# Optimization experiments

Measured on AMD Instinct MI355X. Metric: run time of the kernel, lower is better.

## Reference

```python
"""Hybrid bidirectional latent-token backbone for a diffusion / flow-matching generator (4 layers).

Each layer: adaLN-modulated RMSNorm -> one combined input projection -> three parallel token mixers
(bidirectional RG-LRU, bidirectional RWKV-7 time mixing, bidirectional S5 complex-diagonal SSM scanned
in column-major grid order) -> per-branch projection to D_MODEL, per-channel sigmoid-gated sum, one output
projection -> gated residual; then adaLN-modulated RMSNorm -> SwiGLU -> gated residual. Context tokens are an
un-noised prefix through the same weights (modulated by c_ctx); they only see context, and every latent scan
starts from the final context state of its direction.

Inputs: x (BATCH, SEQ, D_MODEL), c (BATCH, D_MODEL), ctx (BATCH, CTX_LEN, D_MODEL), c_ctx (D_MODEL,),
per-layer parameters stacked along a leading DEPTH axis.
Output: (BATCH, SEQ, D_MODEL) latent stream after the final RMSNorm.
"""
import math
import jax
import jax.numpy as jnp
from jax import lax

D_MODEL = 1024
BATCH = 1
SEQ = 16384
DEPTH = 4

GRID_W = 64
CTX_LEN = 256
N_BRANCH = 3
BRANCH_WIDTH = 512
EPS = 1e-6

LRU_WIDTH = 512
LRU_HEADS = 8
LRU_HEAD_DIM = LRU_WIDTH // LRU_HEADS
LRU_C = 8.0
CONV_W = 4
CONV_LEFT = 2
CONV_RIGHT = CONV_W - 1 - CONV_LEFT

RWKV_WIDTH = 512
RWKV_HEAD_DIM = 64
RWKV_HEADS = RWKV_WIDTH // RWKV_HEAD_DIM
DECAY_LORA = 64
ICLR_LORA = 64
GATE_LORA = 128
RWKV_IN = 3 * RWKV_WIDTH + 2 * DECAY_LORA + 2 * ICLR_LORA + GATE_LORA
RWKV_GN_EPS = 64e-5

S5_WIDTH = 512
S5_GROUP = 16
S5_GROUPS = S5_WIDTH // S5_GROUP
S5_STATE = 64

N_IN = 2 * LRU_WIDTH + RWKV_IN + S5_WIDTH + N_BRANCH * D_MODEL

FFN_HIDDEN = -(-8 * D_MODEL // (3 * 256)) * 256


def rms_norm(x, g):
    xf = x.astype(jnp.float32)
    y = xf * lax.rsqrt(jnp.mean(xf * xf, axis=-1, keepdims=True) + EPS)
    return (y * g.astype(jnp.float32)).astype(x.dtype)


def modulate(xn, shift, scale):
    return xn * (1.0 + scale) + shift


def to_col_major(t, rows):
    b, l, ch = t.shape
    return t.reshape(b, rows, GRID_W, ch).transpose(0, 2, 1, 3).reshape(b, l, ch)


def to_raster(t, rows):
    b, l, ch = t.shape
    return t.reshape(b, GRID_W, rows, ch).transpose(0, 2, 1, 3).reshape(b, l, ch)


def conv_centred(x, w, bias):
    l = x.shape[1]
    xp = jnp.pad(x, ((0, 0), (CONV_LEFT, CONV_RIGHT), (0, 0)))
    out = bias + w[0] * xp[:, 0:l]
    for j in range(1, CONV_W):
        out = out + w[j] * xp[:, j:j + l]
    return out


def _lin_combine(e1, e2):
    a1, b1 = e1
    a2, b2 = e2
    return a1 * a2, a2 * b1 + b2


def linear_scan(a, b, h0, reverse):
    j = -1 if reverse else 0
    b = b.at[:, j].add(a[:, j] * h0)
    _, h = lax.associative_scan(_lin_combine, (a, b), reverse=reverse, axis=1)
    return h, h[:, 0] if reverse else h[:, -1]


def _complex_combine(e1, e2):
    ar1, ai1, br1, bi1 = e1
    ar2, ai2, br2, bi2 = e2
    return (ar2 * ar1 - ai2 * ai1, ar2 * ai1 + ai2 * ar1,
            ar2 * br1 - ai2 * bi1 + br2, ar2 * bi1 + ai2 * br1 + bi2)


def complex_linear_scan(a_re, a_im, b_re, b_im, h0_re, h0_im, reverse):
    j = -1 if reverse else 0
    b_re = b_re.at[:, j].add(a_re[:, j] * h0_re - a_im[:, j] * h0_im)
    b_im = b_im.at[:, j].add(a_re[:, j] * h0_im + a_im[:, j] * h0_re)
    _, _, h_re, h_im = lax.associative_scan(_complex_combine, (a_re, a_im, b_re, b_im), reverse=reverse, axis=1)
    k = 0 if reverse else -1
    return h_re, h_im, h_re[:, k], h_im[:, k]


def rglru_direction(xc, w_a, b_a, w_x, b_x, lam, h0, reverse):
    b, l, _ = xc.shape
    xh = xc.reshape(b, l, LRU_HEADS, LRU_HEAD_DIM)
    gate_r = jax.nn.sigmoid(jnp.einsum('blhi,hij->blhj', xh, w_a).reshape(b, l, LRU_WIDTH) + b_a)
    gate_i = jax.nn.sigmoid(jnp.einsum('blhi,hij->blhj', xh, w_x).reshape(b, l, LRU_WIDTH) + b_x)
    log_a = -LRU_C * gate_r * jax.nn.softplus(-lam)
    a = jnp.exp(log_a)
    u = jnp.sqrt(-jnp.expm1(2.0 * log_a)) * (gate_i * xc)
    return linear_scan(a, u, h0, reverse)


def mixer_rglru(xa, ga, conv_w, conv_b, w_a, b_a, w_x, b_x, lam, h0):
    xc = conv_centred(xa, conv_w, conv_b)
    hs, fins = [], []
    for d in range(2):
        h, f = rglru_direction(xc, w_a[d], b_a[d], w_x[d], b_x[d], lam[d], h0[d], d == 1)
        hs.append(h)
        fins.append(f)
    return jax.nn.gelu(ga) * (hs[0] + hs[1]), jnp.stack(fins)


def token_shift(z, mu):
    zp = jnp.pad(z, ((0, 0), (1, 1), (0, 0)))
    return z + mu * (0.5 * (zp[:, :-2] + zp[:, 2:]) - z)


def wkv7_scan(r, w, k, v, kk, iclr, s0, reverse):
    def step(s, inp):
        r_t, w_t, k_t, v_t, kk_t, a_t = inp
        sa = jnp.einsum('bhvk,bhk->bhv', s, kk_t)
        s = (s * w_t[:, :, None, :] - sa[..., None] * (kk_t * a_t)[:, :, None, :]
             + v_t[..., None] * k_t[:, :, None, :])
        return s, jnp.einsum('bhvk,bhk->bhv', s, r_t)
    xs = tuple(jnp.moveaxis(t, 1, 0) for t in (r, w, k, v, kk, iclr))
    s_fin, y = lax.scan(step, s0, xs, reverse=reverse)
    return jnp.moveaxis(y, 0, 1), s_fin


def mixer_rwkv7(zb, mu, w0, w2, a0, a2, g2, k_k, k_a, r_k, ln_w, ln_b, s0):
    b, l, _ = zb.shape
    zb = token_shift(zb, mu)
    wdt = RWKV_WIDTH
    r, k, v, wd, ad, gd = jnp.split(
        zb, [wdt, 2 * wdt, 3 * wdt, 3 * wdt + 2 * DECAY_LORA, 3 * wdt + 2 * DECAY_LORA + 2 * ICLR_LORA], axis=-1)

    def heads(t):
        return t.reshape(b, l, RWKV_HEADS, RWKV_HEAD_DIM)

    kk = heads(k * k_k)
    kk = kk * lax.rsqrt(jnp.sum(kk * kk, axis=-1, keepdims=True) + 1e-12)
    r_h, v_h = heads(r), heads(v)
    wd = wd.reshape(b, l, 2, DECAY_LORA)
    ad = ad.reshape(b, l, 2, ICLR_LORA)
    ys, bonuses, fins = [], [], []
    for d in range(2):
        w_log = -jax.nn.softplus(-(w0[d] + jnp.tanh(wd[:, :, d]) @ w2[d])) - 0.5
        decay = jnp.exp(-jnp.exp(w_log))
        iclr = jax.nn.sigmoid(a0[d] + ad[:, :, d] @ a2[d])
        k_d = heads(k * (1.0 + (iclr - 1.0) * k_a))
        y_d, s_d = wkv7_scan(r_h, heads(decay), k_d, v_h, kk, heads(iclr), s0[d], d == 1)
        ys.append(y_d)
        bonuses.append(jnp.sum(r_h * k_d * r_k, axis=-1, keepdims=True) * v_h)
        fins.append(s_d)
    y = ys[0] + ys[1]
    mean = jnp.mean(y, axis=-1, keepdims=True)
    var = jnp.mean(jnp.square(y - mean), axis=-1, keepdims=True)
    y = ((y - mean) * lax.rsqrt(var + RWKV_GN_EPS)).reshape(b, l, wdt) * ln_w + ln_b
    y = y + (bonuses[0] + bonuses[1]).reshape(b, l, wdt)
    g = jax.nn.sigmoid(gd) @ g2
    return y * g, jnp.stack(fins)


def s5_direction(u, lam_re, lam_im, log_step, b_re, b_im, c_re, c_im, h0_re, h0_im, reverse):
    step = jnp.exp(log_step)[:, None]
    x_re, ang = lam_re * step, lam_im * step
    mag = jnp.exp(x_re)
    lb_re, lb_im = mag * jnp.cos(ang), mag * jnp.sin(ang)
    nr = jnp.expm1(x_re) * jnp.cos(ang) - 2.0 * jnp.square(jnp.sin(0.5 * ang))
    den = lam_re * lam_re + lam_im * lam_im
    f_re = (nr * lam_re + lb_im * lam_im) / den
    f_im = (lb_im * lam_re - nr * lam_im) / den
    bb_re = f_re[..., None] * b_re - f_im[..., None] * b_im
    bb_im = f_re[..., None] * b_im + f_im[..., None] * b_re
    bu_re = jnp.einsum('blgc,gpc->blgp', u, bb_re)
    bu_im = jnp.einsum('blgc,gpc->blgp', u, bb_im)
    a_re = jnp.broadcast_to(lb_re, bu_re.shape)
    a_im = jnp.broadcast_to(lb_im, bu_im.shape)
    h_re, h_im, fin_re, fin_im = complex_linear_scan(a_re, a_im, bu_re, bu_im, h0_re, h0_im, reverse)
    y = jnp.einsum('blgp,gcp->blgc', h_re, c_re) - jnp.einsum('blgp,gcp->blgc', h_im, c_im)
    return y, jnp.stack([fin_re, fin_im])


def mixer_s5(u, lam_re, lam_im, log_step, b_re, b_im, c_re, c_im, d_skip, w_glu, b_glu, h0):
    b, l, _ = u.shape
    ug = u.reshape(b, l, S5_GROUPS, S5_GROUP)
    ys, fins = [], []
    for d in range(2):
        y_d, f_d = s5_direction(ug, lam_re[d], lam_im[d], log_step[d], b_re[d], b_im[d],
                                c_re[d], c_im[d], h0[d, 0], h0[d, 1], d == 1)
        ys.append(y_d)
        fins.append(f_d)
    y = jax.nn.gelu((ys[0] + ys[1]).reshape(b, l, S5_WIDTH) + d_skip * u)
    return y * jax.nn.sigmoid(y @ w_glu + b_glu), jnp.stack(fins)


def token_mixers(z, lp, h_lru, s_rwkv, h_s5, rows):
    z = z.astype(jnp.float32)
    o1 = LRU_WIDTH
    o2 = 2 * LRU_WIDTH
    o3 = o2 + RWKV_IN
    o4 = o3 + S5_WIDTH
    xa, ga, zb, uc, zg = jnp.split(z, [o1, o2, o3, o4], axis=-1)
    y_a, fin_lru = mixer_rglru(xa, ga, lp['lru_conv_w'], lp['lru_conv_b'], lp['lru_wa'], lp['lru_ba'],
                               lp['lru_wx'], lp['lru_bx'], lp['lru_lam'], h_lru)
    y_b, fin_rwkv = mixer_rwkv7(zb, lp['rwkv_mu'], lp['rwkv_w0'], lp['rwkv_w2'], lp['rwkv_a0'], lp['rwkv_a2'],
                                lp['rwkv_g2'], lp['rwkv_kk'], lp['rwkv_ka'], lp['rwkv_rk'],
                                lp['rwkv_lnw'], lp['rwkv_lnb'], s_rwkv)
    if rows is not None:
        uc = to_col_major(uc, rows)
    y_c, fin_s5 = mixer_s5(uc, lp['s5_lam_re'], lp['s5_lam_im'], lp['s5_log_step'], lp['s5_b_re'],
                           lp['s5_b_im'], lp['s5_c_re'], lp['s5_c_im'], lp['s5_d'], lp['s5_w_glu'],
                           lp['s5_b_glu'], h_s5)
    if rows is not None:
        y_c = to_raster(y_c, rows)
    ys = jnp.stack([y_a, y_b, y_c], axis=2)
    return ys, zg, (fin_lru, fin_rwkv, fin_s5)


def merge_project(ys, zg, w_branch, w_out):
    b, l = ys.shape[:2]
    g = jax.nn.sigmoid(zg).reshape(b, l, N_BRANCH, D_MODEL)
    proj = jnp.einsum('blkw,kwd->blkd', ys, w_branch)
    return jnp.sum(g * proj, axis=2) @ w_out


def swiglu(xn, w_in, w_out):
    gate, up = jnp.split(xn @ w_in, 2, axis=-1)
    return (jax.nn.silu(gate) * up) @ w_out


def setup_inputs(seed: int = 0) -> dict:
    key = jax.random.key(seed)
    keys = iter(jax.random.split(key, 64))
    f32 = jnp.float32

    def nrm(shape, scale):
        return jax.random.normal(next(keys), shape, f32) * scale

    def gain(shape):
        return 1.0 + nrm(shape, 0.02)

    s = jax.random.uniform(next(keys), (DEPTH, 2, LRU_WIDTH), f32, 0.9, 0.999) ** (1.0 / LRU_C)
    lru_lam = jnp.log(s) - jnp.log1p(-s)
    rwkv_w0 = jnp.linspace(-6.0, -1.0, RWKV_WIDTH, dtype=f32) + nrm((DEPTH, 2, RWKV_WIDTH), 0.1)
    s5_shape = (DEPTH, 2, S5_GROUPS, S5_STATE)
    s5_lam_re = -0.5 + nrm(s5_shape, 0.01)
    s5_lam_im = math.pi * jnp.arange(S5_STATE, dtype=f32) + nrm(s5_shape, 0.01)
    s5_log_step = jax.random.uniform(next(keys), (DEPTH, 2, S5_GROUPS), f32, math.log(1e-3), math.log(1e-1))
    blk = (DEPTH, 2, LRU_HEADS, LRU_HEAD_DIM, LRU_HEAD_DIM)
    return {
        'x': nrm((BATCH, SEQ, D_MODEL), 1.0),
        'c': nrm((BATCH, D_MODEL), 1.0),
        'ctx': nrm((BATCH, CTX_LEN, D_MODEL), 1.0),
        'c_ctx': nrm((D_MODEL,), 1.0),
        'w_mod': nrm((DEPTH, D_MODEL, 6 * D_MODEL), 0.5 * D_MODEL ** -0.5),
        'b_mod': nrm((DEPTH, 6 * D_MODEL), 0.02),
        'norm1': gain((DEPTH, D_MODEL)),
        'norm2': gain((DEPTH, D_MODEL)),
        'norm_f': gain((D_MODEL,)),
        'w_in': nrm((DEPTH, D_MODEL, N_IN), D_MODEL ** -0.5),
        'lru_conv_w': nrm((DEPTH, CONV_W, LRU_WIDTH), CONV_W ** -0.5),
        'lru_conv_b': nrm((DEPTH, LRU_WIDTH), 0.02),
        'lru_wa': nrm(blk, LRU_HEAD_DIM ** -0.5),
        'lru_ba': nrm((DEPTH, 2, LRU_WIDTH), 0.02),
        'lru_wx': nrm(blk, LRU_HEAD_DIM ** -0.5),
        'lru_bx': nrm((DEPTH, 2, LRU_WIDTH), 0.02),
        'lru_lam': lru_lam,
        'rwkv_mu': jax.random.uniform(next(keys), (DEPTH, RWKV_IN), f32),
        'rwkv_w0': rwkv_w0,
        'rwkv_w2': nrm((DEPTH, 2, DECAY_LORA, RWKV_WIDTH), 0.1),
        'rwkv_a0': nrm((DEPTH, 2, RWKV_WIDTH), 0.1),
        'rwkv_a2': nrm((DEPTH, 2, ICLR_LORA, RWKV_WIDTH), 0.1),
        'rwkv_g2': nrm((DEPTH, GATE_LORA, RWKV_WIDTH), GATE_LORA ** -0.5),
        'rwkv_kk': 0.85 + nrm((DEPTH, RWKV_WIDTH), 0.02),
        'rwkv_ka': gain((DEPTH, RWKV_WIDTH)),
        'rwkv_rk': nrm((DEPTH, RWKV_HEADS, RWKV_HEAD_DIM), 0.1),
        'rwkv_lnw': gain((DEPTH, RWKV_WIDTH)),
        'rwkv_lnb': nrm((DEPTH, RWKV_WIDTH), 0.02),
        's5_lam_re': s5_lam_re,
        's5_lam_im': s5_lam_im,
        's5_log_step': s5_log_step,
        's5_b_re': nrm((DEPTH, 2, S5_GROUPS, S5_STATE, S5_GROUP), (2 * S5_GROUP) ** -0.5),
        's5_b_im': nrm((DEPTH, 2, S5_GROUPS, S5_STATE, S5_GROUP), (2 * S5_GROUP) ** -0.5),
        's5_c_re': nrm((DEPTH, 2, S5_GROUPS, S5_GROUP, S5_STATE), (2 * S5_STATE) ** -0.5),
        's5_c_im': nrm((DEPTH, 2, S5_GROUPS, S5_GROUP, S5_STATE), (2 * S5_STATE) ** -0.5),
        's5_d': nrm((DEPTH, S5_WIDTH), 1.0),
        's5_w_glu': nrm((DEPTH, S5_WIDTH, S5_WIDTH), S5_WIDTH ** -0.5),
        's5_b_glu': nrm((DEPTH, S5_WIDTH), 0.02),
        'w_branch': nrm((DEPTH, N_BRANCH, BRANCH_WIDTH, D_MODEL), BRANCH_WIDTH ** -0.5),
        'w_out': nrm((DEPTH, D_MODEL, D_MODEL), D_MODEL ** -0.5),
        'w_ffn_in': nrm((DEPTH, D_MODEL, 2 * FFN_HIDDEN), D_MODEL ** -0.5),
        'w_ffn_out': nrm((DEPTH, FFN_HIDDEN, D_MODEL), FFN_HIDDEN ** -0.5),
    }


def reference(x, c, ctx, c_ctx, w_mod, b_mod, norm1, norm2, norm_f, w_in,
              lru_conv_w, lru_conv_b, lru_wa, lru_ba, lru_wx, lru_bx, lru_lam,
              rwkv_mu, rwkv_w0, rwkv_w2, rwkv_a0, rwkv_a2, rwkv_g2, rwkv_kk, rwkv_ka, rwkv_rk,
              rwkv_lnw, rwkv_lnb,
              s5_lam_re, s5_lam_im, s5_log_step, s5_b_re, s5_b_im, s5_c_re, s5_c_im, s5_d,
              s5_w_glu, s5_b_glu,
              w_branch, w_out, w_ffn_in, w_ffn_out):
    f32 = jnp.float32
    bsz, n_tok, _ = x.shape
    rows = n_tok // GRID_W
    h_lat, h_ctx = x, ctx
    cond_lat = jax.nn.silu(c)
    cond_ctx = jax.nn.silu(c_ctx)
    zero_lru = jnp.zeros((2, bsz, LRU_WIDTH), f32)
    zero_rwkv = jnp.zeros((2, bsz, RWKV_HEADS, RWKV_HEAD_DIM, RWKV_HEAD_DIM), f32)
    zero_s5 = jnp.zeros((2, 2, bsz, S5_GROUPS, S5_STATE), f32)
    for i in range(DEPTH):
        last = i == DEPTH - 1
        m_lat = (cond_lat @ w_mod[i] + b_mod[i])[:, None, :]
        m_ctx = cond_ctx @ w_mod[i] + b_mod[i]
        sh1l, sc1l, gt1l, sh2l, sc2l, gt2l = jnp.split(m_lat, 6, axis=-1)
        sh1c, sc1c, gt1c, sh2c, sc2c, gt2c = jnp.split(m_ctx, 6, axis=-1)
        lp = dict(lru_conv_w=lru_conv_w[i], lru_conv_b=lru_conv_b[i], lru_wa=lru_wa[i], lru_ba=lru_ba[i],
                  lru_wx=lru_wx[i], lru_bx=lru_bx[i], lru_lam=lru_lam[i],
                  rwkv_mu=rwkv_mu[i], rwkv_w0=rwkv_w0[i], rwkv_w2=rwkv_w2[i], rwkv_a0=rwkv_a0[i],
                  rwkv_a2=rwkv_a2[i], rwkv_g2=rwkv_g2[i], rwkv_kk=rwkv_kk[i], rwkv_ka=rwkv_ka[i],
                  rwkv_rk=rwkv_rk[i], rwkv_lnw=rwkv_lnw[i], rwkv_lnb=rwkv_lnb[i],
                  s5_lam_re=s5_lam_re[i], s5_lam_im=s5_lam_im[i], s5_log_step=s5_log_step[i],
                  s5_b_re=s5_b_re[i], s5_b_im=s5_b_im[i], s5_c_re=s5_c_re[i], s5_c_im=s5_c_im[i],
                  s5_d=s5_d[i], s5_w_glu=s5_w_glu[i], s5_b_glu=s5_b_glu[i])
        z_ctx = modulate(rms_norm(h_ctx, norm1[i]), sh1c, sc1c) @ w_in[i]
        z_lat = modulate(rms_norm(h_lat, norm1[i]), sh1l, sc1l) @ w_in[i]
        ys_c, zg_c, (st_lru, st_rwkv, st_s5) = token_mixers(z_ctx, lp, zero_lru, zero_rwkv, zero_s5, None)
        ys_l, zg_l, _ = token_mixers(z_lat, lp, st_lru, st_rwkv, st_s5, rows)
        h_lat = h_lat + (gt1l * merge_project(ys_l, zg_l, w_branch[i], w_out[i])).astype(h_lat.dtype)
        h_lat = h_lat + (gt2l * swiglu(modulate(rms_norm(h_lat, norm2[i]), sh2l, sc2l),
                                       w_ffn_in[i], w_ffn_out[i])).astype(h_lat.dtype)
        if not last:
            h_ctx = h_ctx + (gt1c * merge_project(ys_c, zg_c, w_branch[i], w_out[i])).astype(h_ctx.dtype)
            h_ctx = h_ctx + (gt2c * swiglu(modulate(rms_norm(h_ctx, norm2[i]), sh2c, sc2c),
                                           w_ffn_in[i], w_ffn_out[i])).astype(h_ctx.dtype)
    return rms_norm(h_lat, norm_f)
```

## Files before the change

kernel.hip:

```cpp
#define TID_MBCNT 1
#include <hip/hip_runtime.h>
#include <hip/hip_cooperative_groups.h>
#include <cstdio>
namespace cg = cooperative_groups;

#define LAS __attribute__((address_space(3)))
#define UNR _Pragma("unroll")
typedef unsigned short bf16_t;
typedef short bf16x8 __attribute__((ext_vector_type(8)));
typedef float f32x4 __attribute__((ext_vector_type(4)));
typedef unsigned u32x2 __attribute__((ext_vector_type(2)));
typedef unsigned u32x4 __attribute__((ext_vector_type(4)));

constexpr int TOK = 16640, NLAYER = 4;
#ifndef SINGLE_LAUNCH
#define SINGLE_LAUNCH 1
#endif
constexpr int NTHR = 512;
constexpr int LDS_STAGE = 131072;
constexpr int LDS_BYTES = LDS_STAGE + 16;

constexpr size_t SZ_TB512 = (size_t)TOK * 512 * 2;
constexpr size_t OFF_H = 0;
constexpr size_t OFF_HN = OFF_H + (size_t)TOK * 1024 * 4;
constexpr size_t OFF_W1 = OFF_HN + (size_t)TOK * 1024 * 2;
constexpr size_t W_INA = OFF_W1;
constexpr size_t W_LRU = W_INA + (size_t)3584 * 1024 * 2;
constexpr size_t W_LORA = W_LRU + (size_t)2048 * 512 * 2;
constexpr size_t W_S5Y = W_LORA + (size_t)2560 * 384 * 2;
constexpr size_t W_S5E = W_S5Y + (size_t)32 * 256 * 512 * 2;
constexpr size_t W_GLU = W_S5E + (size_t)32 * 256 * 256 * 2;
constexpr size_t OFF_YS = W_GLU + (size_t)512 * 512 * 2;
constexpr size_t OFF_ZB = OFF_YS + 3 * SZ_TB512;
constexpr size_t OFF_MISC = OFF_ZB + (size_t)TOK * 2048 * 2;
constexpr size_t M_MODV = OFF_MISC;
constexpr size_t M_PW = M_MODV + (size_t)4 * 2 * 6144 * 4;
constexpr size_t M_BB = M_PW + (size_t)4 * 2 * 32 * 64 * 17 * 2 * 4;
constexpr size_t M_CA = M_BB + (size_t)4 * 2 * 32 * 64 * 16 * 2 * 4;
constexpr size_t M_CB = M_CA + (size_t)2 * 260 * 512 * 4;
constexpr size_t M_HIN = M_CB + (size_t)2 * 260 * 512 * 4;
constexpr size_t M_KT = M_HIN + (size_t)2 * 260 * 512 * 4;
constexpr size_t M_BAR = OFF_MISC + 16777216 - 16384;
constexpr size_t OFF_X = OFF_MISC + 16777216;
constexpr size_t X_ZA = OFF_X;
constexpr size_t X_XC = X_ZA + (size_t)TOK * 1536 * 2;
constexpr size_t X_LA = X_XC + SZ_TB512;
constexpr size_t X_LU = X_LA + 2 * SZ_TB512;
constexpr size_t X_A5 = X_LU + 2 * SZ_TB512;
constexpr size_t X_LW = OFF_X;
constexpr size_t X_IC = X_LW + 2 * SZ_TB512;
constexpr size_t X_G = X_IC + 2 * SZ_TB512;
constexpr size_t X_YD1 = X_G + SZ_TB512;
constexpr size_t X_LORAA = X_YD1 + SZ_TB512;
constexpr size_t X_PQ = X_LORAA + (size_t)TOK * 384 * 2;
constexpr size_t X_SC = X_PQ + (size_t)16 * 64 * 8192 * 4;
constexpr size_t X_ZG = OFF_X;
constexpr size_t X_ACT = OFF_X;
constexpr size_t W_INZG = X_PQ;
constexpr size_t W_BR = W_INZG + (size_t)3072 * 1024 * 2;
constexpr size_t W_OUT = W_BR + (size_t)3 * 1024 * 512 * 2;
constexpr size_t W_FIN = W_OUT + (size_t)1024 * 1024 * 2;
constexpr size_t W_FOUT = W_FIN + (size_t)5632 * 1024 * 2;
constexpr size_t X_M = W_FOUT + (size_t)1024 * 2816 * 2;
constexpr size_t X_RT = X_SC + (size_t)16 * 64 * 4096 * 4;
constexpr size_t WS_END = X_RT + 2 * SZ_TB512 + 1048576;

struct Params { const float* in[42]; float* out; unsigned char* ws; };

enum { I_X = 0, I_C, I_CTX, I_CCTX, I_WMOD, I_BMOD, I_NORM1, I_NORM2, I_NORMF, I_WIN, I_CONVW, I_CONVB, I_WA, I_BA, I_WX, I_BX, I_LAM,
       I_MU, I_W0, I_W2, I_A0, I_A2, I_G2, I_KK, I_KA, I_RK, I_LNW, I_LNB, I_S5LRE, I_S5LIM, I_S5STEP, I_S5BRE, I_S5BIM, I_S5CRE, I_S5CIM,
       I_S5D, I_WGLU, I_BGLU, I_WBR, I_WOUT, I_WFIN, I_WFOUT };

__device__ __forceinline__ bf16_t f2bf(float f) { unsigned u = __float_as_uint(f); u += 0x7FFFu + ((u >> 16) & 1u); return (bf16_t)(u >> 16); }
__device__ __forceinline__ float bf2f(bf16_t b) { return __uint_as_float(((unsigned)b) << 16); }
typedef __bf16 bf16x2_t __attribute__((ext_vector_type(2)));
typedef float f32x2_t __attribute__((ext_vector_type(2)));
__device__ __forceinline__ unsigned pack2(float a, float b) { f32x2_t v = {a, b}; bf16x2_t r = __builtin_convertvector(v, bf16x2_t); return __builtin_bit_cast(unsigned, r); }
__device__ __forceinline__ void st4bf(bf16_t* p, float a, float b, float c, float d) { u32x2 w; w.x = pack2(a, b); w.y = pack2(c, d); *(u32x2*)p = w; }
__device__ __forceinline__ void ld4bf(const bf16_t* p, float (&o)[4]) { u32x2 w = *(const u32x2*)p; o[0] = __uint_as_float(w.x << 16); o[1] = __uint_as_float(w.x & 0xFFFF0000u); o[2] = __uint_as_float(w.y << 16); o[3] = __uint_as_float(w.y & 0xFFFF0000u); }
__device__ __forceinline__ void ld8bf(const bf16_t* p, float (&o)[8]) { const u32x4 w = *(const u32x4*)p;
    o[0] = __uint_as_float(w.x << 16); o[1] = __uint_as_float(w.x & 0xFFFF0000u); o[2] = __uint_as_float(w.y << 16); o[3] = __uint_as_float(w.y & 0xFFFF0000u);
    o[4] = __uint_as_float(w.z << 16); o[5] = __uint_as_float(w.z & 0xFFFF0000u); o[6] = __uint_as_float(w.w << 16); o[7] = __uint_as_float(w.w & 0xFFFF0000u); }
__device__ __forceinline__ void st8bf(bf16_t* p, const float (&v)[8]) { u32x4 w; w.x = pack2(v[0], v[1]); w.y = pack2(v[2], v[3]); w.z = pack2(v[4], v[5]); w.w = pack2(v[6], v[7]); *(u32x4*)p = w; }
#ifdef OLD_SIGM
__device__ __forceinline__ float sigm(float x) { return 1.0f / (1.0f + __expf(-x)); }
#else
__device__ __forceinline__ float sigm(float x) { return __builtin_amdgcn_rcpf(1.0f + __expf(-x)); }
#endif
__device__ __forceinline__ float softplusf(float x) { return x > 15.f ? x : __logf(1.0f + __expf(x)); }
__device__ __forceinline__ float gelu_t(float x) { float t = tanhf(0.7978845608028654f * (x + 0.044715f * x * x * x)); return 0.5f * x * (1.0f + t); }
__device__ __forceinline__ float silu(float x) { return x * sigm(x); }
__device__ __forceinline__ int tok_of(int dir, int p) { return dir == 0 ? p : (p < 256 ? 255 - p : 16895 - p); }
__device__ __forceinline__ int s5_tok(int p) { if (p < 256) return p; int q = p - 256; return 256 + (q & 255) * 64 + (q >> 8); }
__device__ __forceinline__ float shx(float v, int o, int lane) { return __int_as_float(__builtin_amdgcn_ds_bpermute((lane ^ o) << 2, __float_as_int(v))); }
__device__ __forceinline__ float wave_sum(float v, int lane) {
#pragma unroll
    for (int o = 32; o >= 1; o >>= 1) v += shx(v, o, lane);
    return v;
}
__device__ __forceinline__ float zshift(const bf16_t* ZB, int tk, int col, float mu) {
    const int lo = tk < 256 ? 0 : 256, hi = tk < 256 ? 256 : TOK;
    const float z = bf2f(ZB[(size_t)tk * 2048 + col]);
    const float zp = (tk - 1 >= lo) ? bf2f(ZB[(size_t)(tk - 1) * 2048 + col]) : 0.f;
    const float zn = (tk + 1 < hi) ? bf2f(ZB[(size_t)(tk + 1) * 2048 + col]) : 0.f;
    return z + mu * (0.5f * (zp + zn) - z);
}

constexpr int BM = 256, BK = 64, HALF = 128, HTB = HALF * BK * 2, NXCD = 8, WGM = 8;
__device__ __forceinline__ int lds_byte(int r, int c) { const int st = (r >> 4) * 2 + (c >> 5), rr = r & 15, cc = c & 31, ob = rr * 64 + cc * 2; return st * 1024 + (ob ^ (((ob >> 9) & 1) << 5)); }
__device__ __forceinline__ void stage_rc(int b, int& R, int& C) { const int st = b / 1024, sb = b % 1024, swz = sb ^ (((sb >> 9) & 1) << 5); R = (st >> 1) * 16 + swz / 64; C = (st & 1) * 32 + (swz % 64) / 2; }

struct Unit { int pm, pn, g; };
struct GemmArgs { const bf16_t* A; const bf16_t* Bt; int lda, ldb, K; };

struct StaticOrder {
    int nM, nN, nwg, G, c;
    __device__ void init(int M, int N, int bid_l) { nM = M / BM; nN = N / BM; nwg = nM * nN; G = gridDim.x; c = bid_l; }
    __device__ bool next(int i, Unit& u) const {
        const long L = (long)i * G + c; if (L >= nwg) return false;
        int wgid = (int)L; { const int q = nwg / NXCD, r = nwg % NXCD, xcd = wgid % NXCD, off = wgid / NXCD; wgid = (xcd < r ? xcd * (q + 1) : r * (q + 1) + (xcd - r) * q) + off; }
        const int nig = WGM * nN, gid = wgid / nig, fm = gid * WGM, gsz = (nM - fm) < WGM ? (nM - fm) : WGM;
        u.pm = fm + ((wgid % nig) % gsz); u.pn = (wgid % nig) / gsz; u.g = 0; return true;
    }
    __device__ const char* aptr(const GemmArgs& g, const Unit& u) const { return (const char*)g.A + (size_t)u.pm * 256 * g.lda * 2; }
    __device__ const char* bptr(const GemmArgs& g, const Unit& u) const { return (const char*)g.Bt + (size_t)u.pn * 256 * g.ldb * 2; }
};
struct S5Order {
    int G, c;
    __device__ void init(int shift, int bid_l) { G = gridDim.x; c = (bid_l + shift) % gridDim.x; }
    __device__ bool next(int i, Unit& u) const { const int L = i * G + c; if (L >= 160) return false; u.g = L / 5; u.pm = L % 5; u.pn = 0; return true; }
    __device__ const char* aptr(const GemmArgs& g, const Unit& u) const { return (const char*)g.A + (size_t)(u.g * 1040 + u.pm * 256) * g.lda * 2; }
    __device__ const char* bptr(const GemmArgs& g, const Unit& u) const { return (const char*)g.Bt + (size_t)u.g * 256 * g.ldb * 2; }
};
struct TripleOrder {
    int nM, G, c;
    __device__ void init(int M, int bid_l) { nM = M / BM; G = gridDim.x; c = bid_l; }
    __device__ bool next(int i, Unit& u) const { const int L = (i / 3) * G + c; if (L >= nM * 4) return false; u.pm = L >> 2; u.pn = L & 3; u.g = i % 3; return true; }
    __device__ const char* aptr(const GemmArgs& g, const Unit& u) const { return (const char*)g.A + (size_t)u.g * SZ_TB512 + (size_t)u.pm * 256 * 512 * 2; }
    __device__ const char* bptr(const GemmArgs& g, const Unit& u) const { return (const char*)g.Bt + (size_t)(u.g * 1024 + u.pn * 256) * 512 * 2; }
};

template <class Epi, class Ord>
__device__ __forceinline__ void gemm_phase(LAS unsigned char* lds, const GemmArgs g, const Ord& S, const Epi& E, int tid_l) {
    const int tid = tid_l, wid = __builtin_amdgcn_readfirstlane(tid >> 6), lane = tid & 63, wr = wid >> 2, wc = wid & 3, fr = lane & 15, fq = lane >> 4;
    const int K = g.K, nt = K / BK;
    unsigned voffA, voffB;
    { int R, C; stage_rc(tid * 16, R, C); voffA = (unsigned)(R * g.lda + C) * 2u; voffB = (unsigned)(R * g.ldb + C) * 2u; }
    const size_t p64A = (size_t)64 * g.lda * 2, p64B = (size_t)64 * g.ldb * 2;
    const size_t kstep = (size_t)(BK * 2);
    const size_t hstepA = (size_t)HALF * g.lda * 2, hstepB = (size_t)HALF * g.ldb * 2;
    const unsigned ldsw = (unsigned)wid * 1024u;
    const int aoff = lds_byte(wr * 64 + fr, fq * 8), boff = lds_byte(wc * 32 + fr, fq * 8);
#define PG8_SA(b, h) (((b) * 2 + (h)) * HTB)
#define PG8_SB(b, h) ((4 + (b) * 2 + (h)) * HTB)
#define PG8_STAGE(bufoff, gbase, voff) do { _Pragma("unroll") for (int _i = 0; _i < 2; ++_i) \
        __builtin_amdgcn_global_load_lds((const unsigned*)((const char*)(gbase) + _i * p64_##voff + v_##voff), (LAS unsigned*)(lds + (bufoff) + ldsw + _i * 8192), 16, 0, 0); } while (0)
#define PG8_LDA(dst, b, h) do { _Pragma("unroll") for (int m = 0; m < 4; ++m) _Pragma("unroll") for (int k = 0; k < 2; ++k) dst[m][k] = *(const LAS bf16x8*)(lds + PG8_SA(b, h) + aoff + m * 2048 + k * 1024); } while (0)
#define PG8_LDB(dst, b, h) do { _Pragma("unroll") for (int n = 0; n < 2; ++n) _Pragma("unroll") for (int k = 0; k < 2; ++k) dst[n][k] = *(const LAS bf16x8*)(lds + PG8_SB(b, h) + boff + n * 2048 + k * 1024); } while (0)
#define PG8_MMA(ai, bj, At, Bt) do { __builtin_amdgcn_s_setprio(1); _Pragma("unroll") for (int m = 0; m < 4; ++m) _Pragma("unroll") for (int n = 0; n < 2; ++n) _Pragma("unroll") for (int k = 0; k < 2; ++k) \
        acc[ai][bj][m][n] = __builtin_amdgcn_mfma_f32_16x16x32_bf16(Bt[n][k], At[m][k], acc[ai][bj][m][n], 0, 0, 0); __builtin_amdgcn_s_setprio(0); } while (0)
#define p64_offA p64A
#define p64_offB p64B
#define v_offA voffA
#define v_offB voffB
#define PG8_WAIT_V(n) asm volatile("s_waitcnt vmcnt(" #n ")" ::: "memory")
#define PG8_WAIT_L(n) asm volatile("s_waitcnt lgkmcnt(" #n ")" ::: "memory")
#define PG8_BAR __builtin_amdgcn_s_barrier()
#define PG8_SCHED __builtin_amdgcn_sched_barrier(0)
    Unit cur, nxt; int ui = 0;
    if (!S.next(0, cur)) return;
    f32x4 acc[2][2][4][2];
#pragma unroll
    for (int a = 0; a < 2; ++a)
#pragma unroll
        for (int b = 0; b < 2; ++b)
#pragma unroll
            for (int m = 0; m < 4; ++m)
#pragma unroll
                for (int n = 0; n < 2; ++n) acc[a][b][m][n] = (f32x4){0.f, 0.f, 0.f, 0.f};
    bf16x8 At[4][2], B0[2][2], B1[2][2];
    const char* cA = S.aptr(g, cur); const char* cB = S.bptr(g, cur);
    PG8_STAGE(PG8_SB(0, 0), cB, offB); PG8_STAGE(PG8_SA(0, 0), cA, offA); PG8_STAGE(PG8_SB(0, 1), cB + hstepB, offB); PG8_STAGE(PG8_SA(0, 1), cA + hstepA, offA);
    if (wr == 1) PG8_BAR;
    PG8_WAIT_V(4); PG8_BAR;
    PG8_STAGE(PG8_SB(1, 0), cB + kstep, offB); PG8_STAGE(PG8_SA(1, 0), cA + kstep, offA); PG8_STAGE(PG8_SB(1, 1), cB + hstepB + kstep, offB);
    PG8_WAIT_V(6); PG8_BAR;
    for (;;) {
        const bool has_next = S.next(ui + 1, nxt);
        const char* nA = has_next ? S.aptr(g, nxt) : cA; const char* nB = has_next ? S.bptr(g, nxt) : cB;
        for (int t = 0; t < nt; t += 2) {
            const bool last = (t == nt - 2);
            const char* a1 = cA + (size_t)(t + 1) * kstep;
            const char* a2 = last ? nA : cA + (size_t)(t + 2) * kstep; const char* b2 = last ? nB : cB + (size_t)(t + 2) * kstep;
            const char* a3 = a2 + kstep; const char* b3 = b2 + kstep;
            PG8_LDB(B0, 0, 0); PG8_SCHED; PG8_LDA(At, 0, 0); PG8_STAGE(PG8_SA(1, 1), a1 + hstepA, offA);
            PG8_WAIT_L(8); PG8_BAR; PG8_WAIT_L(0); PG8_MMA(0, 0, At, B0); PG8_BAR; PG8_SCHED;
            PG8_LDB(B1, 0, 1); PG8_STAGE(PG8_SB(0, 0), b2, offB);
            PG8_BAR; PG8_WAIT_L(0); PG8_MMA(0, 1, At, B1); PG8_BAR;
            PG8_LDA(At, 0, 1); PG8_STAGE(PG8_SA(0, 0), a2, offA);
            PG8_BAR; PG8_WAIT_L(0); PG8_MMA(1, 0, At, B0); PG8_BAR; PG8_SCHED;
            PG8_STAGE(PG8_SB(0, 1), b2 + hstepB, offB);
            PG8_WAIT_V(6); PG8_BAR; PG8_MMA(1, 1, At, B1); PG8_BAR;
            PG8_LDB(B0, 1, 0); PG8_SCHED; PG8_LDA(At, 1, 0); PG8_STAGE(PG8_SA(0, 1), a2 + hstepA, offA);
            PG8_WAIT_L(8); PG8_BAR; PG8_WAIT_L(0); PG8_MMA(0, 0, At, B0); PG8_BAR; PG8_SCHED;
            PG8_LDB(B1, 1, 1); PG8_STAGE(PG8_SB(1, 0), b3, offB);
            PG8_BAR; PG8_WAIT_L(0); PG8_MMA(0, 1, At, B1); PG8_BAR;
            PG8_LDA(At, 1, 1); PG8_STAGE(PG8_SA(1, 0), a3, offA);
            PG8_BAR; PG8_WAIT_L(0); PG8_MMA(1, 0, At, B0); PG8_BAR; PG8_SCHED;
            PG8_STAGE(PG8_SB(1, 1), b3 + hstepB, offB);
            PG8_WAIT_V(6); PG8_BAR; PG8_MMA(1, 1, At, B1); PG8_BAR;
        }
        E(acc, cur, wr, wc, fr, fq);
        if (!has_next) break;
#pragma unroll
        for (int a = 0; a < 2; ++a)
#pragma unroll
            for (int b = 0; b < 2; ++b)
#pragma unroll
                for (int m = 0; m < 4; ++m)
#pragma unroll
                    for (int n = 0; n < 2; ++n) acc[a][b][m][n] = (f32x4){0.f, 0.f, 0.f, 0.f};
        cur = nxt; cA = nA; cB = nB; ++ui;
    }
    PG8_WAIT_V(0);
    if (wr == 0) PG8_BAR;
    PG8_BAR;
#undef p64_offA
#undef p64_offB
#undef v_offA
#undef v_offB
#undef PG8_SA
#undef PG8_SB
#undef PG8_STAGE
#undef PG8_LDA
#undef PG8_LDB
#undef PG8_MMA
#undef PG8_WAIT_V
#undef PG8_WAIT_L
#undef PG8_BAR
#undef PG8_SCHED
}

typedef f32x4 AccT[2][2][4][2];
#define EPI_ROWS _Pragma("unroll") for (int ai = 0; ai < 2; ++ai) _Pragma("unroll") for (int m = 0; m < 4; ++m)
#define EPI_BN _Pragma("unroll") for (int bj = 0; bj < 2; ++bj) _Pragma("unroll") for (int n = 0; n < 2; ++n)
#define EPI_B _Pragma("unroll") for (int bj = 0; bj < 2; ++bj)

#define EPI_ROW (__builtin_amdgcn_sched_barrier(0), u.pm * 256 + ai * 128 + wr * 64 + m * 16 + fr)
#define EPI_COL(bj, n) (u.pn * 256 + (bj) * 128 + wc * 32 + (n) * 16 + 4 * fq)

struct EpiZ {
    bf16_t* ZA; bf16_t* ZB;
    __device__ __forceinline__ void operator()(const AccT& acc, const Unit& u, int wr, int wc, int fr, int fq) const {
        EPI_ROWS { const int row = EPI_ROW;
            EPI_BN { const int col = EPI_COL(bj, n); const f32x4 v = acc[ai][bj][m][n];
                bf16_t* dst = col < 1536 ? ZA + (size_t)row * 1536 + col : ZB + (size_t)row * 2048 + (col - 1536);
                st4bf(dst, v[0], v[1], v[2], v[3]); } }
    }
};
struct EpiLruGate {
    const bf16_t* XC; bf16_t* LA; bf16_t* LU; const float* ba; const float* bx; const float* lam;
    __device__ __forceinline__ void operator()(const AccT& acc, const Unit& u, int wr, int wc, int fr, int fq) const {
        EPI_B { __builtin_amdgcn_sched_barrier(0);
            const int g32 = (u.pn * 256 + bj * 128 + wc * 32) >> 5, dir = g32 >> 5, ch = (g32 & 31) * 16 + 4 * fq;
            float pba[4], pbx[4], psp[4];
            UNR for (int j = 0; j < 4; ++j) { const int c = dir * 512 + ch + j; pba[j] = ba[c]; pbx[j] = bx[c]; psp[j] = -8.0f * softplusf(-lam[c]); }
            EPI_ROWS { const int row = EPI_ROW;
                const f32x4 va = acc[ai][bj][m][0], vx = acc[ai][bj][m][1];
                float xc[4]; ld4bf(XC + (size_t)row * 512 + ch, xc);
                float la[4], uu[4];
                UNR for (int j = 0; j < 4; ++j) {
                    const float gr = sigm(va[j] + pba[j]), gi = sigm(vx[j] + pbx[j]);
                    la[j] = gr * psp[j];
                    uu[j] = __fsqrt_rn(fmaxf(1.0f - __expf(2.0f * la[j]), 0.f)) * gi * xc[j]; }
                const size_t o = ((size_t)dir * TOK + row) * 512 + ch;
                st4bf(LA + o, la[0], la[1], la[2], la[3]); st4bf(LU + o, uu[0], uu[1], uu[2], uu[3]); } }
    }
};
struct EpiS5E {
    float* E;
    __device__ __forceinline__ void operator()(const AccT& acc, const Unit& u, int wr, int wc, int fr, int fq) const {
        EPI_ROWS { const int row = EPI_ROW; if (row < 1040) {
            EPI_BN { const int col = EPI_COL(bj, n);
                *(f32x4*)(E + ((size_t)u.g * 1040 + row) * 256 + col) = acc[ai][bj][m][n]; } } }
    }
};
struct EpiS5Y {
    const bf16_t* ZA; bf16_t* YG; const float* dsk;
    __device__ __forceinline__ void operator()(const AccT& acc, const Unit& u, int wr, int wc, int fr, int fq) const {
        EPI_ROWS { const int row = EPI_ROW; if (row < 1040) {
            EPI_BN { const int col = EPI_COL(bj, n); const f32x4 v = acc[ai][bj][m][n];
                const int t = col >> 4, cp = col & 15, tk = s5_tok(row * 16 + t), ch = u.g * 16 + cp;
                float uv[4]; ld4bf(ZA + (size_t)tk * 1536 + 1024 + ch, uv);
                float y[4]; UNR for (int j = 0; j < 4; ++j) y[j] = gelu_t(v[j] + dsk[ch + j] * uv[j]);
                st4bf(YG + (size_t)tk * 512 + ch, y[0], y[1], y[2], y[3]); } } }
    }
};
struct EpiGlu {
    const bf16_t* YG; bf16_t* YC; const float* bg;
    __device__ __forceinline__ void operator()(const AccT& acc, const Unit& u, int wr, int wc, int fr, int fq) const {
        EPI_ROWS { const int row = EPI_ROW;
            EPI_BN { const int col = EPI_COL(bj, n); const f32x4 v = acc[ai][bj][m][n];
                float y[4]; ld4bf(YG + (size_t)row * 512 + col, y);
                UNR for (int j = 0; j < 4; ++j) y[j] *= sigm(v[j] + bg[col + j]);
                st4bf(YC + (size_t)row * 512 + col, y[0], y[1], y[2], y[3]); } }
    }
};
struct EpiLora {
    bf16_t* LW; bf16_t* IC; bf16_t* G; const float* w0; const float* a0;
    __device__ __forceinline__ void operator()(const AccT& acc, const Unit& u, int wr, int wc, int fr, int fq) const {
        const int blk = u.pn >> 1;
        if (blk < 2) {
            EPI_BN { __builtin_amdgcn_sched_barrier(0); const int col = EPI_COL(bj, n); float b[4];
                UNR for (int j = 0; j < 4; ++j) b[j] = w0[col + j];
                EPI_ROWS { const int row = EPI_ROW; const f32x4 v = acc[ai][bj][m][n]; float o[4];
                    UNR for (int j = 0; j < 4; ++j) { const float wl = -softplusf(-(b[j] + v[j])) - 0.5f; o[j] = -__expf(wl); }
                    st4bf(LW + ((size_t)blk * TOK + row) * 512 + (col & 511), o[0], o[1], o[2], o[3]); } }
        } else if (blk < 4) {
            EPI_BN { __builtin_amdgcn_sched_barrier(0); const int col = EPI_COL(bj, n) - 1024; float b[4];
                UNR for (int j = 0; j < 4; ++j) b[j] = a0[col + j];
                EPI_ROWS { const int row = EPI_ROW; const f32x4 v = acc[ai][bj][m][n]; float o[4];
                    UNR for (int j = 0; j < 4; ++j) o[j] = sigm(b[j] + v[j]);
                    st4bf(IC + ((size_t)(blk - 2) * TOK + row) * 512 + (col & 511), o[0], o[1], o[2], o[3]); } }
        } else {
            EPI_ROWS { const int row = EPI_ROW;
                EPI_BN { const int col = EPI_COL(bj, n) - 2048; const f32x4 v = acc[ai][bj][m][n];
                    st4bf(G + (size_t)row * 512 + col, v[0], v[1], v[2], v[3]); } }
        }
    }
};
struct EpiZg {
    bf16_t* ZG; int row0;
    __device__ __forceinline__ void operator()(const AccT& acc, const Unit& u, int wr, int wc, int fr, int fq) const {
        EPI_ROWS { const int row = row0 + EPI_ROW;
            EPI_BN { const int col = EPI_COL(bj, n); const f32x4 v = acc[ai][bj][m][n];
                st4bf(ZG + (size_t)row * 3072 + col, sigm(v[0]), sigm(v[1]), sigm(v[2]), sigm(v[3])); } }
    }
};
struct EpiMerge1 {
    const bf16_t* ZG; bf16_t* M; int row0;
    __device__ __forceinline__ void operator()(const AccT& acc, const Unit& u, int wr, int wc, int fr, int fq) const {
        EPI_ROWS { const int row = row0 + EPI_ROW;
            EPI_BN { const int col = EPI_COL(bj, n); const f32x4 v = acc[ai][bj][m][n];
                float gt[4]; ld4bf(ZG + (size_t)row * 3072 + u.g * 1024 + col, gt);
                float mv[4] = {0.f, 0.f, 0.f, 0.f}; if (u.g) ld4bf(M + (size_t)row * 1024 + col, mv);
                st4bf(M + (size_t)row * 1024 + col, mv[0] + gt[0] * v[0], mv[1] + gt[1] * v[1], mv[2] + gt[2] * v[2], mv[3] + gt[3] * v[3]); } }
    }
};
struct EpiRes {
    float* H; const float* gl; const float* gc; int row0;
    __device__ __forceinline__ void operator()(const AccT& acc, const Unit& u, int wr, int wc, int fr, int fq) const {
        EPI_ROWS { const int row = row0 + EPI_ROW; const float* gv = row < 256 ? gc : gl;
            EPI_BN { const int col = EPI_COL(bj, n); const f32x4 v = acc[ai][bj][m][n];
                float* hp = H + (size_t)row * 1024 + col; f32x4 hv = *(f32x4*)hp; const f32x4 gg = *(const f32x4*)(gv + col);
                hv += gg * v; *(f32x4*)hp = hv; } }
    }
};
struct EpiFfn {
    bf16_t* ACT; int row0;
    __device__ __forceinline__ void operator()(const AccT& acc, const Unit& u, int wr, int wc, int fr, int fq) const {
        EPI_ROWS { const int row = row0 + EPI_ROW;
            EPI_B { const int g32 = (u.pn * 256 + bj * 128 + wc * 32) >> 5, oc = g32 * 16 + 4 * fq;
                const f32x4 g = acc[ai][bj][m][0], up = acc[ai][bj][m][1];
                st4bf(ACT + (size_t)row * 2816 + oc, silu(g[0]) * up[0], silu(g[1]) * up[1], silu(g[2]) * up[2], silu(g[3]) * up[3]); } }
    }
};

template <class Map>
__device__ __forceinline__ void conv_T(const float* src, int src_ld, bf16_t* dst, int Nd, int K, Map map, float* sm, int shift, int tid_l, int bid_l) {
    const int tk = K / 64, ntile = (Nd / 64) * tk;
    for (int t = (bid_l + shift) % gridDim.x; t < ntile; t += gridDim.x) {
        const int n0 = (t / tk) * 64, k0 = (t % tk) * 64;
        { const int n = tid_l & 63, kq = tid_l >> 6; const int col = map(n0 + n);
            for (int e = 0; e < 8; ++e) { const int k = e * 8 + kq; sm[k * 65 + n] = col >= 0 ? src[(size_t)(k0 + k) * src_ld + col] : 0.f; } }
        __syncthreads();
        { const int k = tid_l & 63, nq = tid_l >> 6;
            for (int e = 0; e < 8; ++e) { const int n2 = e * 8 + nq; dst[(size_t)(n0 + n2) * K + k0 + k] = f2bf(sm[k * 65 + n2]); } }
        __syncthreads();
    }
}
struct MapIna { __device__ int operator()(int n) const { return n < 1024 ? n : (n < 1536 ? 2944 + (n - 1024) : (n < 3456 ? 1024 + (n - 1536) : -1)); } };
struct MapOff { int off; __device__ int operator()(int n) const { return off + n; } };
struct MapFfn { __device__ int operator()(int n) const { const int g32 = n >> 5, w = n & 31; return w < 16 ? g32 * 16 + w : 2816 + g32 * 16 + (w - 16); } };

__device__ __forceinline__ void norm_rows(const float* H, const float* nw, const float* modl, const float* modc, int shoff, int scoff, bf16_t* HN, int row_begin, int tid_l, int bid_l) {
    const int wid = tid_l >> 6, lane = tid_l & 63;
    for (int row = row_begin + bid_l * 8 + wid; row < TOK; row += gridDim.x * 8) {
        const float* hp = H + (size_t)row * 1024; const float* mv = row < 256 ? modc : modl;
        f32x4 x[4]; float ss = 0.f;
        UNR for (int e = 0; e < 4; ++e) { x[e] = *(const f32x4*)(hp + e * 256 + lane * 4); ss += x[e][0] * x[e][0] + x[e][1] * x[e][1] + x[e][2] * x[e][2] + x[e][3] * x[e][3]; }
        ss = wave_sum(ss, lane); const float sc = rsqrtf(ss * (1.0f / 1024.0f) + 1e-6f);
        UNR for (int e = 0; e < 4; ++e) { const int c = e * 256 + lane * 4; float y[4];
            UNR for (int j = 0; j < 4; ++j) y[j] = x[e][j] * sc * nw[c + j] * (1.0f + mv[scoff + c + j]) + mv[shoff + c + j];
            st4bf(HN + (size_t)row * 1024 + c, y[0], y[1], y[2], y[3]); }
    }
}

typedef float f32x2 __attribute__((ext_vector_type(2)));
__device__ __forceinline__ float quad_sum(float v) {
    v += __int_as_float(__builtin_amdgcn_mov_dpp(__float_as_int(v), 0xB1, 0xF, 0xF, true));
    v += __int_as_float(__builtin_amdgcn_mov_dpp(__float_as_int(v), 0x4E, 0xF, 0xF, true));
    return v;
}
constexpr int WCH = 260, WNC = 64, WSC = 13, WVEC = 6 * 64;
template <int R, bool WITH_Y>
__device__ __forceinline__ void wkv_steps(f32x2 (&s)[R][8], const float* stg, float* sy, int sys, int nst, int row0, bool hasv, int sub) {
    for (int jj = 0; jj < nst; ++jj) {
        const float* base = stg + jj * WVEC + sub * 16;
        f32x2 kk[8];
#pragma unroll
        for (int i = 0; i < 4; ++i) { const f32x4 t = *(const f32x4*)(base + 64 + i * 4); kk[2 * i] = (f32x2){t[0], t[1]}; kk[2 * i + 1] = (f32x2){t[2], t[3]}; }
        float nsa[R], vv[R];
#pragma unroll
        for (int r = 0; r < R; ++r) { f32x2 a = s[r][0] * kk[0];
#pragma unroll
            for (int i = 1; i < 8; ++i) a = __builtin_elementwise_fma(s[r][i], kk[i], a);
            nsa[r] = -quad_sum(a[0] + a[1]); vv[r] = hasv ? stg[jj * WVEC + 320 + row0 + r] : 0.f; }
        f32x2 w[8], bb[8], kd[8];
#pragma unroll
        for (int i = 0; i < 4; ++i) { const f32x4 t0 = *(const f32x4*)(base + i * 4), t1 = *(const f32x4*)(base + 128 + i * 4), t2 = *(const f32x4*)(base + 192 + i * 4);
            w[2 * i] = (f32x2){t0[0], t0[1]}; w[2 * i + 1] = (f32x2){t0[2], t0[3]}; bb[2 * i] = (f32x2){t1[0], t1[1]}; bb[2 * i + 1] = (f32x2){t1[2], t1[3]};
            kd[2 * i] = (f32x2){t2[0], t2[1]}; kd[2 * i + 1] = (f32x2){t2[2], t2[3]}; }
#pragma unroll
        for (int r = 0; r < R; ++r) { const f32x2 v2 = (f32x2){vv[r], vv[r]}, n2 = (f32x2){nsa[r], nsa[r]};
#pragma unroll
            for (int i = 0; i < 8; ++i) { const f32x2 t = __builtin_elementwise_fma(n2, bb[i], v2 * kd[i]); s[r][i] = __builtin_elementwise_fma(s[r][i], w[i], t); } }
        if (WITH_Y) {
            f32x2 rr[8];
#pragma unroll
            for (int i = 0; i < 4; ++i) { const f32x4 t = *(const f32x4*)(base + 256 + i * 4); rr[2 * i] = (f32x2){t[0], t[1]}; rr[2 * i + 1] = (f32x2){t[2], t[3]}; }
#pragma unroll
            for (int r = 0; r < R; ++r) { f32x2 a = s[r][0] * rr[0];
#pragma unroll
                for (int i = 1; i < 8; ++i) a = __builtin_elementwise_fma(s[r][i], rr[i], a);
                const float y = quad_sum(a[0] + a[1]); if (sub == 0) sy[jj * sys + row0 + r] = y; }
        }
    }
}
__device__ __forceinline__ void wkv_stage_all(float* smem, const bf16_t* ZBp, const bf16_t* LWp, const bf16_t* ICp, float mur, float muk, float muv, float kkwv, float kawv,
                                              int dir, int head, int c0, int sc, int wd, int ln) {
    const int col = head * 64 + ln;
    float zr[7][3], zk[7][3], zv[7][3], lwv[7], icv[7];
#pragma unroll
    for (int it = 0; it < 7; ++it) { const int pr = wd + it * 8;
        if (pr < 4 * WSC) { const int qq = pr / WSC, jj = pr % WSC, tk = tok_of(dir, (c0 + qq) * WCH + sc * WSC + jj);
            const int lo = tk < 256 ? 0 : 256, hi = tk < 256 ? 256 : TOK; const bool hp = tk - 1 >= lo, hn = tk + 1 < hi;
            const bf16_t* z0 = ZBp + (size_t)tk * 2048 + col;
            zr[it][1] = bf2f(z0[0]); zk[it][1] = bf2f(z0[512]); zv[it][1] = bf2f(z0[1024]);
            zr[it][0] = hp ? bf2f(z0[-2048]) : 0.f; zk[it][0] = hp ? bf2f(z0[-2048 + 512]) : 0.f; zv[it][0] = hp ? bf2f(z0[-2048 + 1024]) : 0.f;
            zr[it][2] = hn ? bf2f(z0[2048]) : 0.f; zk[it][2] = hn ? bf2f(z0[2048 + 512]) : 0.f; zv[it][2] = hn ? bf2f(z0[2048 + 1024]) : 0.f;
            const size_t o = ((size_t)dir * TOK + tk) * 512 + col; lwv[it] = bf2f(LWp[o]); icv[it] = bf2f(ICp[o]); } }
#pragma unroll
    for (int it = 0; it < 7; ++it) { const int pr = wd + it * 8;
        if (pr < 4 * WSC) { float* dst = smem + pr * WVEC;
            const float r = zr[it][1] + mur * (0.5f * (zr[it][0] + zr[it][2]) - zr[it][1]);
            const float k = zk[it][1] + muk * (0.5f * (zk[it][0] + zk[it][2]) - zk[it][1]);
            const float v = zv[it][1] + muv * (0.5f * (zv[it][0] + zv[it][2]) - zv[it][1]);
            const float kx = k * kkwv; const float ssq = wave_sum(kx * kx, ln); const float kk = kx * rsqrtf(ssq + 1e-12f);
            const float w = __expf(lwv[it]), ic = icv[it];
            dst[ln] = w; dst[64 + ln] = kk; dst[128 + ln] = kk * ic; dst[192 + ln] = k * (1.0f + (ic - 1.0f) * kawv); dst[256 + ln] = r; dst[320 + ln] = v; } }
}

__device__ __forceinline__ int launder_s(int i) { asm volatile("" : "+s"(i)); return i; }
#define IN(i) (p.in[launder_s(i)])
constexpr int PH_PER_LAYER = 19;
constexpr int NPHASE = 1 + NLAYER * PH_PER_LAYER + 1;

#define ZA ((bf16_t*)(ws + X_ZA))
#define ZB ((bf16_t*)(ws + OFF_ZB))
#define XC ((bf16_t*)(ws + X_XC))
#define LA ((bf16_t*)(ws + X_LA))
#define LU ((bf16_t*)(ws + X_LU))
#define A5 ((bf16_t*)(ws + X_A5))
#define YS ((bf16_t*)(ws + OFF_YS))
#define YA YS
#define YB (YS + (size_t)TOK * 512)
#define YC (YS + (size_t)2 * TOK * 512)
#define S5E ((float*)(ws + OFF_HN))
#define CA ((float*)(ws + M_CA))
#define CB ((float*)(ws + M_CB))
#define HIN ((float*)(ws + M_HIN))
#define LW ((bf16_t*)(ws + X_LW))
#define IC ((bf16_t*)(ws + X_IC))
#define GG ((bf16_t*)(ws + X_G))
#define YD1 ((bf16_t*)(ws + X_YD1))
#define LORAA ((bf16_t*)(ws + X_LORAA))
#define PQ ((float*)(ws + X_PQ))
#define SCS ((float*)(ws + X_SC))
#define RT ((bf16_t*)(ws + X_RT))
#define ZG ((bf16_t*)(ws + X_ZG))
#define ACT ((bf16_t*)(ws + X_ACT))
#define MM ((bf16_t*)(ws + X_M))
template <int KSEL>
__device__ __forceinline__ void run_phase(const Params& p, int ph, unsigned char* shm, int wv) {
    unsigned char* ws = p.ws;
    float* sm = (float*)shm;
    LAS unsigned char* lds = (LAS unsigned char*)shm;
#ifdef TID_MBCNT
    int tid; asm volatile("v_mbcnt_lo_u32_b32 %0, -1, 0\n\tv_mbcnt_hi_u32_b32 %0, -1, %0" : "=v"(tid)); tid += wv * 64;
#else
    int tid = threadIdx.x; asm volatile("" : "+v"(tid)); (void)wv;
#endif
    int bid = blockIdx.x; asm volatile("" : "+s"(bid));
#define wid (tid >> 6)
#define lane (tid & 63)
#define gtid ((size_t)bid * NTHR + tid)
#define gthreads ((size_t)gridDim.x * NTHR)
    float* H = (float*)(ws + OFF_H);
    bf16_t* HN = (bf16_t*)(ws + OFF_HN);
    float* MODV = (float*)(ws + M_MODV);
    float* PW = (float*)(ws + M_PW);
    float* BBT = (float*)(ws + M_BB);

    if (KSEL == 100 && ph != 0) return;
    if (KSEL == 101 && ph != NPHASE - 1) return;
    if (KSEL >= 0 && KSEL < 100 && (ph == 0 || ph == NPHASE - 1)) return;
    if (ph == 0) {
        for (int vb = bid; vb < 48 + 32 + 512; vb += gridDim.x) {
            if (vb < 48) {
                __syncthreads();
                for (int k = tid; k < 1024; k += NTHR) { sm[k] = silu(IN(I_C)[k]); sm[1024 + k] = silu(IN(I_CCTX)[k]); }
                __syncthreads();
                const int idx = vb * NTHR + tid, layer = idx / 6144, n = idx % 6144;
                const float* w = IN(I_WMOD) + (size_t)layer * 1024 * 6144 + n;
                float al = 0.f, ac = 0.f;
                for (int k = 0; k < 1024; ++k) { const float wv = w[(size_t)k * 6144]; al += sm[k] * wv; ac += sm[1024 + k] * wv; }
                const float b = IN(I_BMOD)[layer * 6144 + n];
                MODV[(layer * 2 + 0) * 6144 + n] = al + b; MODV[(layer * 2 + 1) * 6144 + n] = ac + b;
            } else if (vb < 80) {
                const int idx = (vb - 48) * NTHR + tid;
                const int pp = idx & 63, g = (idx >> 6) & 31, ld = idx >> 11;
                const float lre = IN(I_S5LRE)[idx], lim = IN(I_S5LIM)[idx], step = __expf(IN(I_S5STEP)[ld * 32 + g]);
                const float xr = lre * step, ang = lim * step;
                for (int t = 0; t <= 16; ++t) { const float mg = expf(xr * t); PW[((size_t)idx * 17 + t) * 2] = mg * cosf(ang * t); PW[((size_t)idx * 17 + t) * 2 + 1] = mg * sinf(ang * t); }
                const float mg = expf(xr), lbim = mg * sinf(ang), sh = sinf(0.5f * ang);
                const float nr = expm1f(xr) * cosf(ang) - 2.0f * sh * sh, den = lre * lre + lim * lim;
                const float fre = (nr * lre + lbim * lim) / den, fim = (lbim * lre - nr * lim) / den;
                for (int c = 0; c < 16; ++c) { const float br = IN(I_S5BRE)[(size_t)idx * 16 + c], bi = IN(I_S5BIM)[(size_t)idx * 16 + c];
                    BBT[((size_t)idx * 16 + c) * 2] = fre * br - fim * bi; BBT[((size_t)idx * 16 + c) * 2 + 1] = fre * bi + fim * br; }
                (void)pp;
            } else {
                const int cb = vb - 80;
                for (size_t i = (size_t)cb * NTHR + tid; i < (size_t)TOK * 256; i += (size_t)512 * NTHR) {
                    const f32x4 v = i < (size_t)256 * 256 ? ((const f32x4*)IN(I_CTX))[i] : ((const f32x4*)IN(I_X))[i - (size_t)256 * 256];
                    ((f32x4*)H)[i] = v; }
            }
        }
        return;
    }
    if (ph == NPHASE - 1) {
        const float* nw = IN(I_NORMF);
        for (int row = 256 + bid * 8 + wid; row < TOK; row += gridDim.x * 8) {
            const float* hp = H + (size_t)row * 1024; f32x4 x[4]; float ss = 0.f;
            UNR for (int e = 0; e < 4; ++e) { x[e] = *(const f32x4*)(hp + e * 256 + lane * 4); ss += x[e][0] * x[e][0] + x[e][1] * x[e][1] + x[e][2] * x[e][2] + x[e][3] * x[e][3]; }
            ss = wave_sum(ss, lane); const float sc = rsqrtf(ss * (1.0f / 1024.0f) + 1e-6f);
            UNR for (int e = 0; e < 4; ++e) { const int c = e * 256 + lane * 4; f32x4 y; UNR for (int j = 0; j < 4; ++j) y[j] = x[e][j] * sc * nw[c + j];
                *(f32x4*)(p.out + (size_t)(row - 256) * 1024 + c) = y; }
        }
        return;
    }
    const int L = (ph - 1) / PH_PER_LAYER, k = (ph - 1) % PH_PER_LAYER;
    const bool last = (L == NLAYER - 1);
    const float* modl = MODV + (L * 2 + 0) * 6144; const float* modc = MODV + (L * 2 + 1) * 6144;
    const int row0 = last ? 256 : 0, Mrows = last ? 16384 : TOK;

    if (KSEL >= 0 && k != KSEL) return;
    switch (k) {
    case 0: {
        conv_T(IN(I_WIN) + (size_t)L * 1024 * 6528, 6528, (bf16_t*)(ws + W_INA), 3584, 1024, MapIna(), sm, 0, tid, bid);
        conv_T(IN(I_WGLU) + (size_t)L * 512 * 512, 512, (bf16_t*)(ws + W_GLU), 512, 512, MapOff{0}, sm, 128, tid, bid);
        {
            bf16_t* W = (bf16_t*)(ws + W_LRU); const float* pwa = IN(I_WA); const float* pwx = IN(I_WX);
            for (size_t i = gtid; i < (size_t)2048 * 512; i += gthreads) { const int n = (int)(i >> 9), kk = (int)(i & 511);
                const int g32 = n >> 5, which = (n & 31) >> 4, dir = g32 >> 5, ch = (g32 & 31) * 16 + (n & 15), head = ch >> 6, j = ch & 63;
                float v = 0.f; if ((kk >> 6) == head) v = (which ? pwx : pwa)[((((size_t)L * 2 + dir) * 8 + head) * 64 + (kk & 63)) * 64 + j];
                W[i] = f2bf(v); }
        }
        {
            bf16_t* W = (bf16_t*)(ws + W_LORA);
            for (size_t i = gtid; i < (size_t)2560 * 384; i += gthreads) { const int n = (int)(i / 384), kk = (int)(i % 384);
                const int blk = n >> 9, ch = n & 511; float v = 0.f;
                if (blk < 2) { if ((kk >> 6) == blk) v = IN(I_W2)[(((size_t)L * 2 + blk) * 64 + (kk & 63)) * 512 + ch]; }
                else if (blk < 4) { if ((kk >> 6) == blk) v = IN(I_A2)[(((size_t)L * 2 + (blk - 2)) * 64 + (kk & 63)) * 512 + ch]; }
                else { if (kk >= 256) v = IN(I_G2)[((size_t)L * 128 + (kk - 256)) * 512 + ch]; }
                W[i] = f2bf(v); }
        }
        {
            float* KT = (float*)(ws + M_KT);
            const float* cre = IN(I_S5CRE) + (size_t)L * 2 * 32 * 16 * 64; const float* cim = IN(I_S5CIM) + (size_t)L * 2 * 32 * 16 * 64;
            const float* pw = PW + (size_t)L * 2 * 32 * 64 * 17 * 2; const float* bb = BBT + (size_t)L * 2 * 32 * 64 * 16 * 2;
            for (size_t i = gtid; i < (size_t)2 * 32 * 16 * 256; i += gthreads) {
                const int c = (int)(i & 15), cp = (int)((i >> 4) & 15), tau = (int)((i >> 8) & 15), dg = (int)(i >> 12);
                const float* cr = cre + ((size_t)dg * 16 + cp) * 64; const float* ci = cim + ((size_t)dg * 16 + cp) * 64;
                const float* pwd = pw + (size_t)dg * 64 * 34 + tau * 2; const float* bbd = bb + (size_t)dg * 64 * 32 + c * 2;
                float v = 0.f;
#pragma unroll 8
                for (int pp = 0; pp < 64; ++pp) { const float pr = pwd[pp * 34], pi = pwd[pp * 34 + 1], br = bbd[pp * 32], bi = bbd[pp * 32 + 1];
                    v += cr[pp] * (pr * br - pi * bi) - ci[pp] * (pr * bi + pi * br); }
                KT[i] = v; }
        }
        norm_rows(H, IN(I_NORM1) + L * 1024, modl, modc, 0, 1024, HN, 0, tid, bid);
    } break;
    case 1: {
        GemmArgs g{HN, (const bf16_t*)(ws + W_INA), 1024, 1024, 1024}; StaticOrder S; S.init(TOK, 3584, bid);
        gemm_phase(lds, g, S, EpiZ{ZA, ZB}, tid);
    } break;
    case 2: {
        const float* cw = IN(I_CONVW) + L * 2048; const float* cb = IN(I_CONVB) + L * 512;
        { const int cg8 = (int)(gtid & 63) * 8; float w0[8], w1[8], w2[8], w3[8], b8[8];
          UNR for (int e = 0; e < 8; ++e) { w0[e] = cw[cg8 + e]; w1[e] = cw[512 + cg8 + e]; w2[e] = cw[1024 + cg8 + e]; w3[e] = cw[1536 + cg8 + e]; b8[e] = cb[cg8 + e]; }
          for (size_t tk0 = gtid >> 6; tk0 < (size_t)TOK; tk0 += gthreads >> 6) { const int tk = (int)tk0, lo = tk < 256 ? 0 : 256, hi = tk < 256 ? 256 : TOK;
            float x0[8], x1[8], x2[8], x3[8], a[8]; const bf16_t* zp = ZA + (size_t)tk * 1536 + cg8;
            if (tk - 2 >= lo) ld8bf(zp - 2 * 1536, x0); else { UNR for (int e = 0; e < 8; ++e) x0[e] = 0.f; }
            if (tk - 1 >= lo) ld8bf(zp - 1536, x1); else { UNR for (int e = 0; e < 8; ++e) x1[e] = 0.f; }
            ld8bf(zp, x2);
            if (tk + 1 < hi) ld8bf(zp + 1536, x3); else { UNR for (int e = 0; e < 8; ++e) x3[e] = 0.f; }
            UNR for (int e = 0; e < 8; ++e) a[e] = b8[e] + w0[e] * x0[e] + w1[e] * x1[e] + w2[e] * x2[e] + w3[e] * x3[e];
            st8bf(XC + (size_t)tk * 512 + cg8, a); } }
        for (size_t i = gtid; i < (size_t)32 * 1040 * 16; i += gthreads) { const int j = (int)(i & 15); const int s = (int)((i >> 4) % 1040), g = (int)((i >> 4) / 1040);
            const int tk = s5_tok(s * 16 + j); const u32x4* src = (const u32x4*)(ZA + (size_t)tk * 1536 + 1024 + g * 16); u32x4* dst = (u32x4*)(A5 + ((size_t)g * 1040 + s) * 512 + j * 16);
            dst[0] = src[0]; dst[1] = src[1]; }
        {
            bf16_t* WY = (bf16_t*)(ws + W_S5Y); bf16_t* WE = (bf16_t*)(ws + W_S5E); const float* KT = (const float*)(ws + M_KT);
            const float* cre = IN(I_S5CRE) + (size_t)L * 2 * 32 * 16 * 64; const float* cim = IN(I_S5CIM) + (size_t)L * 2 * 32 * 16 * 64;
            const float* pw = PW + (size_t)L * 2 * 32 * 64 * 17 * 2; const float* bb = BBT + (size_t)L * 2 * 32 * 64 * 16 * 2;
            for (size_t i8 = gtid; i8 < (size_t)32 * 256 * 64; i8 += gthreads) {
                const int kk0 = (int)(i8 & 63) * 8, n = (int)((i8 >> 6) & 255), g = (int)(i8 >> 14), t = n >> 4, cp = n & 15; float v[8];
                if (kk0 < 256) { const int j = kk0 >> 4, c0 = kk0 & 15;
                    UNR for (int e = 0; e < 8; ++e) v[e] = 0.f;
                    if (t >= j) { const float* kp = KT + ((((size_t)0 * 32 + g) * 16 + (t - j)) * 16 + cp) * 16 + c0; const f32x4 a0 = *(const f32x4*)kp, a1 = *(const f32x4*)(kp + 4);
                        UNR for (int e = 0; e < 4; ++e) { v[e] += a0[e]; v[4 + e] += a1[e]; } }
                    if (j >= t) { const float* kp = KT + ((((size_t)1 * 32 + g) * 16 + (j - t)) * 16 + cp) * 16 + c0; const f32x4 a0 = *(const f32x4*)kp, a1 = *(const f32x4*)(kp + 4);
                        UNR for (int e = 0; e < 4; ++e) { v[e] += a0[e]; v[4 + e] += a1[e]; } } }
                else { const int d = (kk0 - 256) >> 7, pp0 = ((kk0 - 256) & 127) >> 1; const int ep = d == 0 ? t + 1 : 16 - t;
                    const f32x4 cr = *(const f32x4*)(cre + ((size_t)(d * 32 + g) * 16 + cp) * 64 + pp0), ci = *(const f32x4*)(cim + ((size_t)(d * 32 + g) * 16 + cp) * 64 + pp0);
                    UNR for (int e = 0; e < 4; ++e) { const float* pq = pw + ((size_t)(d * 32 + g) * 64 + pp0 + e) * 34 + ep * 2; const float pr = pq[0], pi = pq[1];
                        v[2 * e] = cr[e] * pr - ci[e] * pi; v[2 * e + 1] = -(cr[e] * pi + ci[e] * pr); } }
                st8bf(WY + i8 * 8, v); }
            for (size_t i8 = gtid; i8 < (size_t)32 * 256 * 32; i8 += gthreads) {
                const int kk0 = (int)(i8 & 31) * 8, n = (int)((i8 >> 5) & 255), g = (int)(i8 >> 13), d = n >> 7, pp = (n & 127) >> 1, ri = n & 1, j = kk0 >> 4, c0 = kk0 & 15;
                const int ep = d == 0 ? 15 - j : j;
                const float pr = pw[((size_t)(d * 32 + g) * 64 + pp) * 34 + ep * 2], pi = pw[((size_t)(d * 32 + g) * 64 + pp) * 34 + ep * 2 + 1];
                const float* bp = bb + ((size_t)(d * 32 + g) * 64 + pp) * 32 + c0 * 2; float v[8];
                UNR for (int e = 0; e < 8; e += 2) { const f32x4 b4 = *(const f32x4*)(bp + e * 2);
                    v[e] = ri == 0 ? pr * b4[0] - pi * b4[1] : pr * b4[1] + pi * b4[0]; v[e + 1] = ri == 0 ? pr * b4[2] - pi * b4[3] : pr * b4[3] + pi * b4[2]; }
                st8bf(WE + i8 * 8, v); }
        }
    } break;
    case 3: {
        { GemmArgs g{XC, (const bf16_t*)(ws + W_LRU), 512, 512, 512}; StaticOrder S; S.init(TOK, 2048, bid);
          gemm_phase(lds, g, S, EpiLruGate{XC, LA, LU, IN(I_BA) + L * 1024, IN(I_BX) + L * 1024, IN(I_LAM) + L * 1024}, tid); }
        asm volatile("" : "+v"(tid));
        { GemmArgs g{A5, (const bf16_t*)(ws + W_S5E), 512, 256, 256}; S5Order S; S.init(248, bid);
          gemm_phase(lds, g, S, EpiS5E{S5E}, tid); }
    } break;
    case 4: {
        for (int task = bid; task < 520 + 256; task += gridDim.x) {
            if (task < 520) { const int c = task >> 1, dir = task & 1, ch = tid; float As = 0.f, Bs = 0.f;
                for (int j0 = 0; j0 < 64; j0 += 16) { float la[16], uu[16];
                    UNR for (int j = 0; j < 16; ++j) { const int tk = tok_of(dir, c * 64 + j0 + j); const size_t o = ((size_t)dir * TOK + tk) * 512 + ch; la[j] = bf2f(LA[o]); uu[j] = bf2f(LU[o]); }
                    UNR for (int j = 0; j < 16; ++j) { As += la[j]; Bs = __expf(la[j]) * Bs + uu[j]; } }
                CA[(dir * 260 + c) * 512 + ch] = As; CB[(dir * 260 + c) * 512 + ch] = Bs;
            } else {
                const int idx = (task - 520) * 32 + (tid & 31), seg = tid >> 5;
                const int pp = idx & 63, dir = (idx >> 6) & 1, g = idx >> 7;
                const float* pw = PW + ((((size_t)L * 2 + dir) * 32 + g) * 64 + pp) * 34; const float ar = pw[32], ai = pw[33];
                const int cb = dir * 128 + pp * 2;
                float hr = 0.f, hi = 0.f, pr = 1.f, pi = 0.f;
                for (int q0 = seg * 65; q0 < seg * 65 + 65; q0 += 13) { float er[13], ei[13];
                    UNR for (int j = 0; j < 13; ++j) { const int q = q0 + j, sx = dir == 0 ? q : (q < 16 ? 15 - q : 1055 - q); const float* ep = S5E + ((size_t)g * 1040 + sx) * 256 + cb; er[j] = ep[0]; ei[j] = ep[1]; }
                    UNR for (int j = 0; j < 13; ++j) { const float nr = ar * hr - ai * hi + er[j], ni = ar * hi + ai * hr + ei[j]; hr = nr; hi = ni;
                        const float qr = ar * pr - ai * pi, qi = ar * pi + ai * pr; pr = qr; pi = qi; } }
                __syncthreads();
                sm[(seg * 32 + (tid & 31)) * 2] = hr; sm[(seg * 32 + (tid & 31)) * 2 + 1] = hi;
                __syncthreads();
                hr = 0.f; hi = 0.f;
                for (int k2 = 0; k2 < seg; ++k2) { const float er = sm[(k2 * 32 + (tid & 31)) * 2], ei = sm[(k2 * 32 + (tid & 31)) * 2 + 1];
                    const float nr = pr * hr - pi * hi + er, ni = pr * hi + pi * hr + ei; hr = nr; hi = ni; }
                for (int q0 = seg * 65; q0 < seg * 65 + 65; q0 += 13) { float er[13], ei[13];
                    UNR for (int j = 0; j < 13; ++j) { const int q = q0 + j, sx = dir == 0 ? q : (q < 16 ? 15 - q : 1055 - q); const float* ep = S5E + ((size_t)g * 1040 + sx) * 256 + cb; er[j] = ep[0]; ei[j] = ep[1]; }
                    UNR for (int j = 0; j < 13; ++j) { const int q = q0 + j, sx = dir == 0 ? q : (q < 16 ? 15 - q : 1055 - q);
                        *(unsigned*)(A5 + ((size_t)g * 1040 + sx) * 512 + 256 + cb) = pack2(hr, hi);
                        const float nr = ar * hr - ai * hi + er[j], ni = ar * hi + ai * hr + ei[j]; hr = nr; hi = ni; } }
                __syncthreads();
            }
        }
    } break;
    case 5: {
        if (bid < 2) { const int dir = bid, ch = tid; float h = 0.f;
            for (int c0 = 0; c0 < 260; c0 += 13) { float a[13], b[13];
                UNR for (int j = 0; j < 13; ++j) { a[j] = CA[(dir * 260 + c0 + j) * 512 + ch]; b[j] = CB[(dir * 260 + c0 + j) * 512 + ch]; }
                UNR for (int j = 0; j < 13; ++j) { HIN[(dir * 260 + c0 + j) * 512 + ch] = h; h = __expf(a[j]) * h + b[j]; } } }
        __syncthreads(); asm volatile("" : "+v"(tid));
        { GemmArgs g{A5, (const bf16_t*)(ws + W_S5Y), 512, 512, 512}; S5Order S; S.init(254, bid);
          gemm_phase(lds, g, S, EpiS5Y{ZA, XC, IN(I_S5D) + L * 512}, tid); }
    } break;
    case 6: {
        for (int ct = bid; ct < 260; ct += gridDim.x) { const int ch = tid;
            float h = HIN[(0 * 260 + ct) * 512 + ch];
            for (int j0 = 0; j0 < 64; j0 += 16) { float la[16], uu[16];
                UNR for (int j = 0; j < 16; ++j) { const size_t o = (size_t)(ct * 64 + j0 + j) * 512 + ch; la[j] = bf2f(LA[o]); uu[j] = bf2f(LU[o]); }
                UNR for (int j = 0; j < 16; ++j) { const size_t o = (size_t)(ct * 64 + j0 + j) * 512 + ch; h = __expf(la[j]) * h + uu[j]; YA[o] = f2bf(h); } }
            const int c1 = ct < 4 ? 3 - ct : 263 - ct; h = HIN[(1 * 260 + c1) * 512 + ch];
            for (int j0 = 0; j0 < 64; j0 += 16) { float la[16], uu[16], ga[16], hf[16];
                UNR for (int j = 0; j < 16; ++j) { const int tk = ct * 64 + 63 - j0 - j; const size_t o = (size_t)tk * 512 + ch, o1 = (size_t)TOK * 512 + o;
                    la[j] = bf2f(LA[o1]); uu[j] = bf2f(LU[o1]); ga[j] = bf2f(ZA[(size_t)tk * 1536 + 512 + ch]); hf[j] = bf2f(YA[o]); }
                UNR for (int j = 0; j < 16; ++j) { const int tk = ct * 64 + 63 - j0 - j; const size_t o = (size_t)tk * 512 + ch;
                    h = __expf(la[j]) * h + uu[j]; YA[o] = f2bf(gelu_t(ga[j]) * (hf[j] + h)); } } }
        __syncthreads(); asm volatile("" : "+v"(tid));
        { GemmArgs g{XC, (const bf16_t*)(ws + W_GLU), 512, 512, 512}; StaticOrder S; S.init(TOK, 512, bid);
          gemm_phase(lds, g, S, EpiGlu{XC, YC, IN(I_BGLU) + L * 512}, tid); }
    } break;
    case 7: {
        const float* mu = IN(I_MU) + L * 1920;
        for (size_t i = gtid; i < (size_t)TOK * 48; i += gthreads) { const int tk = (int)(i / 48), q = (int)(i % 48) * 8;
            const int lo = tk < 256 ? 0 : 256, hi = tk < 256 ? 256 : TOK; const bf16_t* zp = ZB + (size_t)tk * 2048 + 1536 + q;
            float z[8], zp1[8], zn1[8], o[8];
            ld8bf(zp, z);
            if (tk - 1 >= lo) ld8bf(zp - 2048, zp1); else { UNR for (int e = 0; e < 8; ++e) zp1[e] = 0.f; }
            if (tk + 1 < hi) ld8bf(zp + 2048, zn1); else { UNR for (int e = 0; e < 8; ++e) zn1[e] = 0.f; }
            UNR for (int e = 0; e < 8; ++e) { const float zz = z[e] + mu[1536 + q + e] * (0.5f * (zp1[e] + zn1[e]) - z[e]); o[e] = q < 128 ? tanhf(zz) : (q < 256 ? zz : sigm(zz)); }
            st8bf(LORAA + (size_t)tk * 384 + q, o); }
    } break;
    case 8: {
        GemmArgs g{LORAA, (const bf16_t*)(ws + W_LORA), 384, 384, 384}; StaticOrder S; S.init(TOK, 2560, bid);
        gemm_phase(lds, g, S, EpiLora{LW, IC, GG, IN(I_W0) + L * 1024, IN(I_A0) + L * 1024}, tid);
    } break;
    case 9: {
        const float* mu = IN(I_MU) + L * 1920; const float* kkw = IN(I_KK) + L * 512; const float* kaw = IN(I_KA) + L * 512;
        for (int t4 = bid; t4 < 16 * WNC / 4; t4 += gridDim.x) {
            const int q = wid >> 1, half = wid & 1, task = t4 * 4 + q, hd = task / WNC, c = task % WNC;
            const int sub = tid & 3, row0 = ((tid & 63) >> 2) * 4;
            const int pcol = (hd & 7) * 64 + lane; const float mur = mu[pcol], muk = mu[512 + pcol], muv = mu[1024 + pcol], kkwv = kkw[pcol], kawv = kaw[pcol];
            f32x2 s[4][8]; float* sy = sm + 4 * WSC * WVEC;
            UNR for (int r = 0; r < 4; ++r) UNR for (int i = 0; i < 8; ++i) { const int ch = sub * 16 + 2 * i;
                s[r][i] = (f32x2){(half == 1 && row0 + r == ch) ? 1.f : 0.f, (half == 1 && row0 + r == ch + 1) ? 1.f : 0.f}; }
            for (int sc = 0; sc < WCH / WSC; ++sc) {
                __syncthreads();
                wkv_stage_all(sm, ZB, LW, IC, mur, muk, muv, kkwv, kawv, hd >> 3, hd & 7, (t4 * 4) % WNC, sc, wid, lane);
                __syncthreads();
                wkv_steps<4, true>(s, sm + q * WSC * WVEC, sy + q * WSC * 128 + half * 64, 128, WSC, row0, half == 0, sub);
                __syncthreads();
                { const int dir = hd >> 3, head = hd & 7; bf16_t* YD = dir == 0 ? YB : YD1;
                  for (int e = tid; e < 4 * WSC * 128; e += NTHR) { const int qq = e / (WSC * 128), jj = (e >> 7) % WSC, rw = e & 127, tk = tok_of(dir, ((t4 * 4) % WNC + qq) * WCH + sc * WSC + jj);
                      if (rw < 64) YD[(size_t)tk * 512 + head * 64 + rw] = f2bf(sy[e]); else RT[((size_t)dir * TOK + tk) * 512 + head * 64 + (rw - 64)] = f2bf(sy[e]); } }
            }
            UNR for (int r = 0; r < 4; ++r) { float* dst = PQ + ((size_t)hd * WNC + c) * 8192 + half * 4096 + (row0 + r) * 64 + sub * 16;
                UNR for (int i = 0; i < 8; i += 2) *(f32x4*)(dst + 2 * i) = (f32x4){s[r][i][0], s[r][i][1], s[r][i + 1][0], s[r][i + 1][1]}; }
        }
    } break;
    case 10: {
        for (int task = bid; task < 128; task += gridDim.x) { const int hd = task >> 3, rg = task & 7, r = tid >> 6, i = tid & 63, vrow = rg * 8 + r;
            float sv = 0.f; float* Ps = sm + 512;
            const float* P0 = PQ + ((size_t)hd * WNC) * 8192;
            f32x4 pa = *(const f32x4*)(P0 + 4096 + tid * 8), pb = *(const f32x4*)(P0 + 4096 + tid * 8 + 4); float qc = P0[vrow * 64 + i];
            for (int c = 0; c < WNC; ++c) {
                __syncthreads();
                *(f32x4*)(Ps + tid * 8) = pa; *(f32x4*)(Ps + tid * 8 + 4) = pb; sm[r * 64 + i] = sv;
                SCS[((size_t)hd * WNC + c) * 4096 + vrow * 64 + i] = sv;
                float a2 = qc;
                if (c + 1 < WNC) { const float* P1 = PQ + ((size_t)hd * WNC + c + 1) * 8192; pa = *(const f32x4*)(P1 + 4096 + tid * 8); pb = *(const f32x4*)(P1 + 4096 + tid * 8 + 4); qc = P1[vrow * 64 + i]; }
                __syncthreads();
#pragma unroll 16
                for (int a = 0; a < 64; ++a) a2 += sm[r * 64 + a] * Ps[a * 64 + i];
                sv = a2;
            }
            __syncthreads();
        }
    } break;
    case 11: {
        for (int task = bid; task < 16 * WNC; task += gridDim.x) { const int hd = task / WNC, c = task % WNC, dir = hd >> 3, head = hd & 7;
            float sc_[64];
            { const float* src = SCS + ((size_t)hd * WNC + c) * 4096 + lane * 64; UNR for (int i = 0; i < 64; i += 4) { const f32x4 t = *(const f32x4*)(src + i); sc_[i] = t[0]; sc_[i + 1] = t[1]; sc_[i + 2] = t[2]; sc_[i + 3] = t[3]; } }
            __syncthreads();
            for (int e = tid; e < WCH * 8; e += NTHR) { const int t = e >> 3, i8 = (e & 7) * 8; float v8[8];
                ld8bf(RT + ((size_t)dir * TOK + tok_of(dir, c * WCH + t)) * 512 + head * 64 + i8, v8);
                *(f32x4*)(sm + t * 64 + i8) = (f32x4){v8[0], v8[1], v8[2], v8[3]}; *(f32x4*)(sm + t * 64 + i8 + 4) = (f32x4){v8[4], v8[5], v8[6], v8[7]}; }
            __syncthreads();
            bf16_t* YD = dir == 0 ? YB : YD1;
            for (int t = wid; t < WCH; t += 8) { const size_t o = (size_t)tok_of(dir, c * WCH + t) * 512 + head * 64 + lane;
                float a0 = bf2f(YD[o]), a1 = 0.f, a2 = 0.f, a3 = 0.f; const float* rt = sm + t * 64;
                UNR for (int i = 0; i < 64; i += 4) { const f32x4 r4 = *(const f32x4*)(rt + i); a0 = fmaf(sc_[i], r4[0], a0); a1 = fmaf(sc_[i + 1], r4[1], a1); a2 = fmaf(sc_[i + 2], r4[2], a2); a3 = fmaf(sc_[i + 3], r4[3], a3); }
                YD[o] = f2bf((a0 + a1) + (a2 + a3)); }
        }
    } break;
    case 12: {
        const float* mu = IN(I_MU) + L * 1920; const float* kaw = IN(I_KA) + L * 512; const float* rk = IN(I_RK) + L * 512;
        const float* lnw = IN(I_LNW) + L * 512; const float* lnb = IN(I_LNB) + L * 512;
        for (int wt0 = (bid * 8 + wid) * 4; wt0 < TOK * 8; wt0 += gridDim.x * 8 * 4) {
            float yv[4], rz[4][3], kz[4][3], vz[4][3], i0[4], i1[4], gv[4];
            UNR for (int u = 0; u < 4; ++u) { const int wt = wt0 + u, tk = wt >> 3, col = (wt & 7) * 64 + lane; const size_t o = (size_t)tk * 512 + col;
                const int lo = tk < 256 ? 0 : 256, hi = tk < 256 ? 256 : TOK; const bool hp = tk - 1 >= lo, hn = tk + 1 < hi; const bf16_t* z0 = ZB + (size_t)tk * 2048 + col;
                yv[u] = bf2f(YB[o]) + bf2f(YD1[o]); i0[u] = bf2f(IC[o]); i1[u] = bf2f(IC[(size_t)TOK * 512 + o]); gv[u] = bf2f(GG[o]);
                rz[u][1] = bf2f(z0[0]); kz[u][1] = bf2f(z0[512]); vz[u][1] = bf2f(z0[1024]);
                rz[u][0] = hp ? bf2f(z0[-2048]) : 0.f; kz[u][0] = hp ? bf2f(z0[-2048 + 512]) : 0.f; vz[u][0] = hp ? bf2f(z0[-2048 + 1024]) : 0.f;
                rz[u][2] = hn ? bf2f(z0[2048]) : 0.f; kz[u][2] = hn ? bf2f(z0[2048 + 512]) : 0.f; vz[u][2] = hn ? bf2f(z0[2048 + 1024]) : 0.f; }
            UNR for (int u = 0; u < 4; ++u) { const int wt = wt0 + u, tk = wt >> 3, col = (wt & 7) * 64 + lane; const size_t o = (size_t)tk * 512 + col;
                const float y = yv[u];
                const float mean = wave_sum(y, lane) * (1.0f / 64.0f); const float dv = y - mean; const float var = wave_sum(dv * dv, lane) * (1.0f / 64.0f);
                float yn = dv * rsqrtf(var + 64e-5f) * lnw[col] + lnb[col];
                const float r = rz[u][1] + mu[col] * (0.5f * (rz[u][0] + rz[u][2]) - rz[u][1]);
                const float kx = kz[u][1] + mu[512 + col] * (0.5f * (kz[u][0] + kz[u][2]) - kz[u][1]);
                const float v = vz[u][1] + mu[1024 + col] * (0.5f * (vz[u][0] + vz[u][2]) - vz[u][1]);
                const float kd0 = kx * (1.0f + (i0[u] - 1.0f) * kaw[col]), kd1 = kx * (1.0f + (i1[u] - 1.0f) * kaw[col]);
                const float bon = wave_sum(r * (kd0 + kd1) * rk[col], lane);
                yn += bon * v;
                YB[o] = f2bf(yn * gv[u]); } }
        __syncthreads();
        conv_T(IN(I_WIN) + (size_t)L * 1024 * 6528, 6528, (bf16_t*)(ws + W_INZG), 3072, 1024, MapOff{3456}, sm, 0, tid, bid);
        for (int kb = 0; kb < 3; ++kb) conv_T(IN(I_WBR) + ((size_t)L * 3 + kb) * 512 * 1024, 1024, (bf16_t*)(ws + W_BR) + (size_t)kb * 1024 * 512, 1024, 512, MapOff{0}, sm, kb * 64, tid, bid);
        conv_T(IN(I_WOUT) + (size_t)L * 1024 * 1024, 1024, (bf16_t*)(ws + W_OUT), 1024, 1024, MapOff{0}, sm, 192, tid, bid);
        conv_T(IN(I_WFIN) + (size_t)L * 1024 * 5632, 5632, (bf16_t*)(ws + W_FIN), 5632, 1024, MapFfn(), sm, 0, tid, bid);
        conv_T(IN(I_WFOUT) + (size_t)L * 2816 * 1024, 1024, (bf16_t*)(ws + W_FOUT), 1024, 2816, MapOff{0}, sm, 128, tid, bid);
        norm_rows(H, IN(I_NORM1) + L * 1024, modl, modc, 0, 1024, HN, row0, tid, bid);
    } break;
    case 13: {
        GemmArgs g{HN + (size_t)row0 * 1024, (const bf16_t*)(ws + W_INZG), 1024, 1024, 1024}; StaticOrder S; S.init(Mrows, 3072, bid);
        gemm_phase(lds, g, S, EpiZg{ZG, row0}, tid);
    } break;
    case 14: {
        GemmArgs g{YS + (size_t)row0 * 512, (const bf16_t*)(ws + W_BR), 512, 512, 512}; TripleOrder S; S.init(Mrows, bid);
        gemm_phase(lds, g, S, EpiMerge1{ZG, MM, row0}, tid);
    } break;
    case 15: {
        GemmArgs g{MM + (size_t)row0 * 1024, (const bf16_t*)(ws + W_OUT), 1024, 1024, 1024}; StaticOrder S; S.init(Mrows, 1024, bid);
        gemm_phase(lds, g, S, EpiRes{H, modl + 2048, modc + 2048, row0}, tid);
    } break;
    case 16: {
        norm_rows(H, IN(I_NORM2) + L * 1024, modl, modc, 3072, 4096, HN, row0, tid, bid);
    } break;
    case 17: {
        GemmArgs g{HN + (size_t)row0 * 1024, (const bf16_t*)(ws + W_FIN), 1024, 1024, 1024}; StaticOrder S; S.init(Mrows, 5632, bid);
        gemm_phase(lds, g, S, EpiFfn{ACT, row0}, tid);
    } break;
    case 18: {
        GemmArgs g{ACT + (size_t)row0 * 2816, (const bf16_t*)(ws + W_FOUT), 2816, 2816, 2816}; StaticOrder S; S.init(Mrows, 1024, bid);
        gemm_phase(lds, g, S, EpiRes{H, modl + 5120, modc + 5120, row0}, tid);
    } break;
    }
}

#undef wid
#undef lane
#undef gtid
#undef gthreads
#define XB_TMO      128
#define XB_XCNT(j)  (256  + 64 * (j))
#define XB_XSUB(j)  (1280 + 64 * (j))
#define XB_XGEN(j)  (2304 + 64 * (j))
#define XB_TOP      3328
#define XB_TOPGEN   3392
#define XCD_BAR_WORDS 3456
#define XB_SPIN_CAP (1u << 18)
__device__ __forceinline__ unsigned xb_ld(unsigned* p)              { return __hip_atomic_load(p, __ATOMIC_RELAXED, __HIP_MEMORY_SCOPE_AGENT); }
__device__ __forceinline__ unsigned xb_add(unsigned* p, unsigned v) { return __hip_atomic_fetch_add(p, v, __ATOMIC_RELAXED, __HIP_MEMORY_SCOPE_AGENT); }
__device__ __forceinline__ unsigned xb_xcc_id() { return (unsigned)__builtin_amdgcn_s_getreg((3 << 11) | 20) & 0xFu; }
#define XB_SPIN(cond, bar) do { unsigned _sp = 0; while (cond) { __builtin_amdgcn_s_sleep(1); \
    if ((++_sp & 255u) == 0u) { if (xb_ld(&(bar)[XB_TMO])) break; if (_sp > XB_SPIN_CAP) { atomicAdd(&(bar)[XB_TMO], 1u); break; } } } } while (0)
struct XcdBarrier { unsigned* bar; unsigned x; volatile LAS unsigned* st; };
__device__ __forceinline__ XcdBarrier xcd_barrier_post(unsigned* bar, volatile LAS unsigned* st) {
    XcdBarrier b; b.bar = bar; b.x = xb_xcc_id(); b.st = st;
    if (threadIdx.x == 0) (void)xb_add(&bar[XB_XCNT(b.x)], 1u);
    return b;
}
__device__ __forceinline__ void xcd_barrier_complete(unsigned* bar, unsigned x, unsigned& nloc, unsigned& nx) {
    const unsigned G = gridDim.x * gridDim.y * gridDim.z;
    unsigned sum, cnt, mine, sp = 0u;
    for (;;) {
        sum = 0u; cnt = 0u; mine = 0u;
#pragma unroll
        for (unsigned j = 0; j < 16; ++j) { const unsigned c = xb_ld(&bar[XB_XCNT(j)]); sum += c; cnt += (c > 0u) ? 1u : 0u; mine = (j == x) ? c : mine; }
        if (sum == G) break;
        __builtin_amdgcn_s_sleep(1);
        if ((++sp & 255u) == 0u) { if (xb_ld(&bar[XB_TMO])) break; if (sp > XB_SPIN_CAP) { atomicAdd(&bar[XB_TMO], 1u); break; } }
    }
    nloc = mine > 0u ? mine : 1u; nx = cnt > 0u ? cnt : 1u;
}
__device__ __forceinline__ void xcd_barrier(const XcdBarrier& b) {
    asm volatile("s_waitcnt vmcnt(0) lgkmcnt(0)" ::: "memory");
    __syncthreads();
    if (threadIdx.x == 0) {
        unsigned* bar = b.bar;
        __builtin_amdgcn_s_waitcnt(0);
        unsigned nloc = b.st[0], nx = b.st[1];
        if (nloc == 0u) { xcd_barrier_complete(bar, b.x, nloc, nx); b.st[0] = nloc; b.st[1] = nx; }
        const unsigned old = xb_add(&bar[XB_XSUB(b.x)], 1u);
        const unsigned gen = old / nloc;
        if (old + 1u == (gen + 1u) * nloc) {
            __builtin_amdgcn_fence(__ATOMIC_RELEASE, "agent");
            asm volatile("s_waitcnt vmcnt(0)" ::: "memory");
            const unsigned og = xb_add(&bar[XB_TOP], 1u);
            const unsigned tg = og / nx;
            if (og + 1u == (tg + 1u) * nx) xb_add(&bar[XB_TOPGEN], 1u);
            else XB_SPIN(xb_ld(&bar[XB_TOPGEN]) == tg, bar);
            __builtin_amdgcn_fence(__ATOMIC_ACQUIRE, "agent");
            xb_add(&bar[XB_XGEN(b.x)], 1u);
            asm volatile("s_waitcnt vmcnt(0)" ::: "memory");
        } else {
            XB_SPIN(xb_ld(&bar[XB_XGEN(b.x)]) == gen, bar);
            __builtin_amdgcn_fence(__ATOMIC_ACQUIRE, "agent");
            asm volatile("s_waitcnt vmcnt(0)" ::: "memory");
        }
    }
    __syncthreads();
}
__device__ __forceinline__ void grid_bar(unsigned* ctr, unsigned target) {
    asm volatile("s_waitcnt vmcnt(0) lgkmcnt(0)" ::: "memory");
    __syncthreads();
    if (threadIdx.x == 0) {
        __builtin_amdgcn_fence(__ATOMIC_RELEASE, "agent");
        asm volatile("s_waitcnt vmcnt(0)" ::: "memory");
        __hip_atomic_fetch_add(ctr, 1u, __ATOMIC_RELAXED, __HIP_MEMORY_SCOPE_AGENT);
        while (__hip_atomic_load(ctr, __ATOMIC_RELAXED, __HIP_MEMORY_SCOPE_AGENT) < target) __builtin_amdgcn_s_sleep(2);
    }
    if (threadIdx.x < 64) {
        __builtin_amdgcn_fence(__ATOMIC_ACQUIRE, "agent");
        asm volatile("s_waitcnt vmcnt(0)" ::: "memory");
    }
    __syncthreads();
}
#if SINGLE_LAUNCH
__global__ void __launch_bounds__(NTHR, 2) fwd_megakernel(Params p, int ph_lo, int ph_hi) {
    extern __shared__ __attribute__((aligned(16))) unsigned char shm[];
    volatile LAS unsigned* xst = (volatile LAS unsigned*)((LAS unsigned char*)shm + LDS_STAGE);
    if (threadIdx.x < 2) xst[threadIdx.x] = 0u;
    if (blockIdx.x == 0) for (int i = threadIdx.x; i < XCD_BAR_WORDS; i += NTHR) __hip_atomic_store((unsigned*)(p.ws + M_BAR) + i, 0u, __ATOMIC_RELAXED, __HIP_MEMORY_SCOPE_AGENT);
    __syncthreads();
    { cg::grid_group grid = cg::this_grid(); grid.sync(); }
    const int wv = __builtin_amdgcn_readfirstlane(threadIdx.x >> 6);
    const XcdBarrier xb = xcd_barrier_post((unsigned*)(p.ws + M_BAR), xst);
#ifdef USE_CG_SYNC
#define MK_SYNC do { asm volatile("s_waitcnt vmcnt(0) lgkmcnt(0)" ::: "memory"); __syncthreads(); cg::this_grid().sync(); } while (0)
#else
#define MK_SYNC xcd_barrier(xb)
#endif
#ifdef MK_SWITCH
    for (int ph = 0; ph < NPHASE; ++ph) { run_phase<-1>(p, ph, shm, wv); if (ph + 1 < NPHASE) MK_SYNC; }
}
#else
    run_phase<100>(p, 0, shm, wv); MK_SYNC;
#define MK_LAYER(LL) do { const int base = 1 + (LL) * PH_PER_LAYER; \
        run_phase<0>(p, base + 0, shm, wv); MK_SYNC;   run_phase<1>(p, base + 1, shm, wv); MK_SYNC;   run_phase<2>(p, base + 2, shm, wv); MK_SYNC; \
        run_phase<3>(p, base + 3, shm, wv); MK_SYNC;   run_phase<4>(p, base + 4, shm, wv); MK_SYNC;   run_phase<5>(p, base + 5, shm, wv); MK_SYNC; \
        run_phase<6>(p, base + 6, shm, wv); MK_SYNC;   run_phase<7>(p, base + 7, shm, wv); MK_SYNC;   run_phase<8>(p, base + 8, shm, wv); MK_SYNC; \
        run_phase<9>(p, base + 9, shm, wv); MK_SYNC;   run_phase<10>(p, base + 10, shm, wv); MK_SYNC; run_phase<11>(p, base + 11, shm, wv); MK_SYNC; \
        run_phase<12>(p, base + 12, shm, wv); MK_SYNC; run_phase<13>(p, base + 13, shm, wv); MK_SYNC; run_phase<14>(p, base + 14, shm, wv); MK_SYNC; \
        run_phase<15>(p, base + 15, shm, wv); MK_SYNC; run_phase<16>(p, base + 16, shm, wv); MK_SYNC; run_phase<17>(p, base + 17, shm, wv); MK_SYNC; \
        run_phase<18>(p, base + 18, shm, wv); MK_SYNC; } while (0)
    MK_LAYER(0); MK_LAYER(1); MK_LAYER(2); MK_LAYER(3);
    run_phase<101>(p, NPHASE - 1, shm, wv);
}
#endif
#endif
template <int KSEL>
__global__ void __launch_bounds__(NTHR, 2) phase_kernel(Params p, int ph) {
    extern __shared__ __attribute__((aligned(16))) unsigned char shm[];
    run_phase<KSEL>(p, ph, shm, __builtin_amdgcn_readfirstlane(threadIdx.x >> 6));
}
template <int KSEL> static void launch_phase(const Params& p, int ph, int grid, hipStream_t stream) {
    static bool attr = false;
    if (!attr) { (void)hipFuncSetAttribute((const void*)phase_kernel<KSEL>, hipFuncAttributeMaxDynamicSharedMemorySize, LDS_BYTES); attr = true; }
    phase_kernel<KSEL><<<grid, NTHR, LDS_BYTES, stream>>>(p, ph);
}

extern "C" void kernel_launch(void* const* d_in, const int* in_sizes, int n_in, void* d_out, int out_size, void* d_ws, size_t ws_size, hipStream_t stream) {
    static int grid = 0;
    if (grid == 0) {
        if (n_in != 42 || ws_size < WS_END) { fprintf(stderr, "kernel_launch: unexpected n_in %d or ws %zu < %zu\n", n_in, ws_size, (size_t)WS_END); grid = -1; return; }
        int dev = 0, cus = 0;
        (void)hipGetDevice(&dev); (void)hipDeviceGetAttribute(&cus, hipDeviceAttributeMultiprocessorCount, dev);
#if SINGLE_LAUNCH
        if (hipFuncSetAttribute((const void*)fwd_megakernel, hipFuncAttributeMaxDynamicSharedMemorySize, LDS_BYTES) != hipSuccess) { fprintf(stderr, "hipFuncSetAttribute failed\n"); grid = -1; return; }
#endif
        (void)hipGetLastError();
        grid = cus;
    }
    if (grid < 0) return;
    Params p{};
    for (int i = 0; i < 42; ++i) p.in[i] = (const float*)d_in[i];
    p.out = (float*)d_out; p.ws = (unsigned char*)d_ws;
#if SINGLE_LAUNCH
    (void)hipMemsetAsync((unsigned char*)d_ws + M_BAR, 0, 16384, stream);
    int lo = 0, hi = NPHASE;
    void* args[] = {&p, &lo, &hi};
    hipError_t e = hipLaunchCooperativeKernel((const void*)fwd_megakernel, dim3(grid), dim3(NTHR), args, LDS_BYTES, stream);
    if (e != hipSuccess) fprintf(stderr, "cooperative launch failed: %s (grid %d)\n", hipGetErrorString(e), grid);
#else
    for (int ph = 0; ph < NPHASE; ++ph) {
        if (ph == 0) { launch_phase<100>(p, ph, grid, stream); continue; }
        if (ph == NPHASE - 1) { launch_phase<101>(p, ph, grid, stream); continue; }
        switch ((ph - 1) % PH_PER_LAYER) {
        case 0: launch_phase<0>(p, ph, grid, stream); break;   case 1: launch_phase<1>(p, ph, grid, stream); break;
        case 2: launch_phase<2>(p, ph, grid, stream); break;   case 3: launch_phase<3>(p, ph, grid, stream); break;
        case 4: launch_phase<4>(p, ph, grid, stream); break;   case 5: launch_phase<5>(p, ph, grid, stream); break;
        case 6: launch_phase<6>(p, ph, grid, stream); break;   case 7: launch_phase<7>(p, ph, grid, stream); break;
        case 8: launch_phase<8>(p, ph, grid, stream); break;   case 9: launch_phase<9>(p, ph, grid, stream); break;
        case 10: launch_phase<10>(p, ph, grid, stream); break; case 11: launch_phase<11>(p, ph, grid, stream); break;
        case 12: launch_phase<12>(p, ph, grid, stream); break; case 13: launch_phase<13>(p, ph, grid, stream); break;
        case 14: launch_phase<14>(p, ph, grid, stream); break; case 15: launch_phase<15>(p, ph, grid, stream); break;
        case 16: launch_phase<16>(p, ph, grid, stream); break; case 17: launch_phase<17>(p, ph, grid, stream); break;
        case 18: launch_phase<18>(p, ph, grid, stream); break;
        }
    }
#endif
}
```

Measured before the change: 9.425 ms.

## Split-K the context-row tiles of residual GEMMs and defer reduction to norm

The residual output GEMMs (out-proj and FFN-down) now cover latent rows as normal tiles plus the 256 context rows as split-K units that write fp32 partials to a scratch buffer. The following RMSNorm phase sums the partials, applies the gate, and updates H for context rows. This spreads the context tile work over more workgroups to cut tail imbalance, at the cost of extra partial-buffer traffic. The diff also specialises the WKV step on whether v is present and batches loads in the RWKV correction loop.

```diff
diff --git a/kernel.hip b/kernel.hip
--- a/kernel.hip
+++ b/kernel.hip
@@ -110,40 +110,51 @@
 __device__ __forceinline__ int lds_byte(int r, int c) { const int st = (r >> 4) * 2 + (c >> 5), rr = r & 15, cc = c & 31, ob = rr * 64 + cc * 2; return st * 1024 + (ob ^ (((ob >> 9) & 1) << 5)); }
 __device__ __forceinline__ void stage_rc(int b, int& R, int& C) { const int st = b / 1024, sb = b % 1024, swz = sb ^ (((sb >> 9) & 1) << 5); R = (st >> 1) * 16 + swz / 64; C = (st & 1) * 32 + (swz % 64) / 2; }
 
-struct Unit { int pm, pn, g; };
+struct Unit { int pm, pn, g, kt0, nt; };
 struct GemmArgs { const bf16_t* A; const bf16_t* Bt; int lda, ldb, K; };
 
 struct StaticOrder {
-    int nM, nN, nwg, G, c;
-    __device__ void init(int M, int N, int bid_l) { nM = M / BM; nN = N / BM; nwg = nM * nN; G = gridDim.x; c = bid_l; }
+    int nM, nN, nwg, G, c, KT;
+    __device__ void init(int M, int N, int bid_l, int K) { nM = M / BM; nN = N / BM; nwg = nM * nN; G = gridDim.x; c = bid_l; KT = K / BK; }
     __device__ bool next(int i, Unit& u) const {
         const long L = (long)i * G + c; if (L >= nwg) return false;
         int wgid = (int)L; { const int q = nwg / NXCD, r = nwg % NXCD, xcd = wgid % NXCD, off = wgid / NXCD; wgid = (xcd < r ? xcd * (q + 1) : r * (q + 1) + (xcd - r) * q) + off; }
         const int nig = WGM * nN, gid = wgid / nig, fm = gid * WGM, gsz = (nM - fm) < WGM ? (nM - fm) : WGM;
-        u.pm = fm + ((wgid % nig) % gsz); u.pn = (wgid % nig) / gsz; u.g = 0; return true;
+        u.pm = fm + ((wgid % nig) % gsz); u.pn = (wgid % nig) / gsz; u.g = 0; u.kt0 = 0; u.nt = KT; return true;
     }
     __device__ const char* aptr(const GemmArgs& g, const Unit& u) const { return (const char*)g.A + (size_t)u.pm * 256 * g.lda * 2; }
     __device__ const char* bptr(const GemmArgs& g, const Unit& u) const { return (const char*)g.Bt + (size_t)u.pn * 256 * g.ldb * 2; }
 };
 struct S5Order {
-    int G, c;
-    __device__ void init(int shift, int bid_l) { G = gridDim.x; c = (bid_l + shift) % gridDim.x; }
-    __device__ bool next(int i, Unit& u) const { const int L = i * G + c; if (L >= 160) return false; u.g = L / 5; u.pm = L % 5; u.pn = 0; return true; }
+    int G, c, KT;
+    __device__ void init(int shift, int bid_l, int K) { G = gridDim.x; c = (bid_l + shift) % gridDim.x; KT = K / BK; }
+    __device__ bool next(int i, Unit& u) const { const int L = i * G + c; if (L >= 160) return false; u.g = L / 5; u.pm = L % 5; u.pn = 0; u.kt0 = 0; u.nt = KT; return true; }
     __device__ const char* aptr(const GemmArgs& g, const Unit& u) const { return (const char*)g.A + (size_t)(u.g * 1040 + u.pm * 256) * g.lda * 2; }
     __device__ const char* bptr(const GemmArgs& g, const Unit& u) const { return (const char*)g.Bt + (size_t)u.g * 256 * g.ldb * 2; }
 };
 struct TripleOrder {
     int nM, G, c;
     __device__ void init(int M, int bid_l) { nM = M / BM; G = gridDim.x; c = bid_l; }
-    __device__ bool next(int i, Unit& u) const { const int L = (i / 3) * G + c; if (L >= nM * 4) return false; u.pm = L >> 2; u.pn = L & 3; u.g = i % 3; return true; }
+    __device__ bool next(int i, Unit& u) const { const int L = (i / 3) * G + c; if (L >= nM * 4) return false; u.pm = L >> 2; u.pn = L & 3; u.g = i % 3; u.kt0 = 0; u.nt = 8; return true; }
     __device__ const char* aptr(const GemmArgs& g, const Unit& u) const { return (const char*)g.A + (size_t)u.g * SZ_TB512 + (size_t)u.pm * 256 * 512 * 2; }
     __device__ const char* bptr(const GemmArgs& g, const Unit& u) const { return (const char*)g.Bt + (size_t)(u.g * 1024 + u.pn * 256) * 512 * 2; }
 };
 
+struct ResOrder {
+    StaticOrder so; int nsplit;
+    __device__ void init(int nsplit_, int bid_l, int K) { so.init(16384, 1024, bid_l, K); nsplit = nsplit_; }
+    __device__ bool next(int i, Unit& u) const {
+        const int L = i * so.G + so.c;
+        if (L < so.nwg) { so.next(i, u); u.pm += 1; return true; }
+        const int sidx = L - so.nwg; if (sidx >= nsplit) return false;
+        u.pm = 0; u.pn = sidx & 3; u.kt0 = (sidx >> 2) * 4; u.nt = 4; u.g = 1; return true;
+    }
+    __device__ const char* aptr(const GemmArgs& g, const Unit& u) const { return (const char*)g.A + (size_t)u.pm * 256 * g.lda * 2 + (size_t)u.kt0 * 128; }
+    __device__ const char* bptr(const GemmArgs& g, const Unit& u) const { return (const char*)g.Bt + (size_t)u.pn * 256 * g.ldb * 2 + (size_t)u.kt0 * 128; }
+};
 template <class Epi, class Ord>
 __device__ __forceinline__ void gemm_phase(LAS unsigned char* lds, const GemmArgs g, const Ord& S, const Epi& E, int tid_l) {
     const int tid = tid_l, wid = __builtin_amdgcn_readfirstlane(tid >> 6), lane = tid & 63, wr = wid >> 2, wc = wid & 3, fr = lane & 15, fq = lane >> 4;
-    const int K = g.K, nt = K / BK;
     unsigned voffA, voffB;
     { int R, C; stage_rc(tid * 16, R, C); voffA = (unsigned)(R * g.lda + C) * 2u; voffB = (unsigned)(R * g.ldb + C) * 2u; }
     const size_t p64A = (size_t)64 * g.lda * 2, p64B = (size_t)64 * g.ldb * 2;
@@ -187,6 +198,7 @@
     PG8_WAIT_V(6); PG8_BAR;
     for (;;) {
         const bool has_next = S.next(ui + 1, nxt);
+        const int nt = cur.nt;
         const char* nA = has_next ? S.aptr(g, nxt) : cA; const char* nB = has_next ? S.bptr(g, nxt) : cB;
         for (int t = 0; t < nt; t += 2) {
             const bool last = (t == nt - 2);
@@ -348,12 +360,18 @@
     }
 };
 struct EpiRes {
-    float* H; const float* gl; const float* gc; int row0;
+    float* H; const float* gl; const float* gc; int row0; float* part;
     __device__ __forceinline__ void operator()(const AccT& acc, const Unit& u, int wr, int wc, int fr, int fq) const {
-        EPI_ROWS { const int row = row0 + EPI_ROW; const float* gv = row < 256 ? gc : gl;
-            EPI_BN { const int col = EPI_COL(bj, n); const f32x4 v = acc[ai][bj][m][n];
-                float* hp = H + (size_t)row * 1024 + col; f32x4 hv = *(f32x4*)hp; const f32x4 gg = *(const f32x4*)(gv + col);
-                hv += gg * v; *(f32x4*)hp = hv; } }
+        if (u.g == 0) {
+            EPI_ROWS { const int row = row0 + EPI_ROW; const float* gv = row < 256 ? gc : gl;
+                EPI_BN { const int col = EPI_COL(bj, n); const f32x4 v = acc[ai][bj][m][n];
+                    float* hp = H + (size_t)row * 1024 + col; f32x4 hv = *(f32x4*)hp; const f32x4 gg = *(const f32x4*)(gv + col);
+                    hv += gg * v; *(f32x4*)hp = hv; } }
+        } else {
+            EPI_ROWS { const int row = row0 + EPI_ROW; const float* gv = row < 256 ? gc : gl;
+                EPI_BN { const int col = EPI_COL(bj, n); const f32x4 v = acc[ai][bj][m][n];
+                    *(f32x4*)(part + ((size_t)(u.kt0 >> 2) * 256 + row) * 1024 + col) = v; (void)gv; } }
+        }
     }
 };
 struct EpiFfn {
@@ -383,12 +401,18 @@
 struct MapOff { int off; __device__ int operator()(int n) const { return off + n; } };
 struct MapFfn { __device__ int operator()(int n) const { const int g32 = n >> 5, w = n & 31; return w < 16 ? g32 * 16 + w : 2816 + g32 * 16 + (w - 16); } };
 
-__device__ __forceinline__ void norm_rows(const float* H, const float* nw, const float* modl, const float* modc, int shoff, int scoff, bf16_t* HN, int row_begin, int tid_l, int bid_l) {
+__device__ __forceinline__ void norm_rows(float* H, const float* nw, const float* modl, const float* modc, int shoff, int scoff, bf16_t* HN, int row_begin, int tid_l, int bid_l,
+                                          const float* part, int nparts, const float* pgate) {
     const int wid = tid_l >> 6, lane = tid_l & 63;
     for (int row = row_begin + bid_l * 8 + wid; row < TOK; row += gridDim.x * 8) {
-        const float* hp = H + (size_t)row * 1024; const float* mv = row < 256 ? modc : modl;
+        float* hp = H + (size_t)row * 1024; const float* mv = row < 256 ? modc : modl;
         f32x4 x[4]; float ss = 0.f;
-        UNR for (int e = 0; e < 4; ++e) { x[e] = *(const f32x4*)(hp + e * 256 + lane * 4); ss += x[e][0] * x[e][0] + x[e][1] * x[e][1] + x[e][2] * x[e][2] + x[e][3] * x[e][3]; }
+        UNR for (int e = 0; e < 4; ++e) x[e] = *(const f32x4*)(hp + e * 256 + lane * 4);
+        if (part && row < 256) {
+            UNR for (int e = 0; e < 4; ++e) { const int c = e * 256 + lane * 4; f32x4 a = (f32x4){0.f, 0.f, 0.f, 0.f};
+                for (int k = 0; k < nparts; ++k) a += *(const f32x4*)(part + ((size_t)k * 256 + row) * 1024 + c);
+                x[e] += *(const f32x4*)(pgate + c) * a; *(f32x4*)(hp + c) = x[e]; } }
+        UNR for (int e = 0; e < 4; ++e) ss += x[e][0] * x[e][0] + x[e][1] * x[e][1] + x[e][2] * x[e][2] + x[e][3] * x[e][3];
         ss = wave_sum(ss, lane); const float sc = rsqrtf(ss * (1.0f / 1024.0f) + 1e-6f);
         UNR for (int e = 0; e < 4; ++e) { const int c = e * 256 + lane * 4; float y[4];
             UNR for (int j = 0; j < 4; ++j) y[j] = x[e][j] * sc * nw[c + j] * (1.0f + mv[scoff + c + j]) + mv[shoff + c + j];
@@ -403,8 +427,8 @@
     return v;
 }
 constexpr int WCH = 260, WNC = 64, WSC = 13, WVEC = 6 * 64;
-template <int R, bool WITH_Y>
-__device__ __forceinline__ void wkv_steps(f32x2 (&s)[R][8], const float* stg, float* sy, int sys, int nst, int row0, bool hasv, int sub) {
+template <int R, bool WITH_Y, bool HASV>
+__device__ __forceinline__ void wkv_steps(f32x2 (&s)[R][8], const float* stg, float* sy, int sys, int nst, int row0, int sub) {
     for (int jj = 0; jj < nst; ++jj) {
         const float* base = stg + jj * WVEC + sub * 16;
         f32x2 kk[8];
@@ -415,16 +439,16 @@
         for (int r = 0; r < R; ++r) { f32x2 a = s[r][0] * kk[0];
 #pragma unroll
             for (int i = 1; i < 8; ++i) a = __builtin_elementwise_fma(s[r][i], kk[i], a);
-            nsa[r] = -quad_sum(a[0] + a[1]); vv[r] = hasv ? stg[jj * WVEC + 320 + row0 + r] : 0.f; }
+            nsa[r] = -quad_sum(a[0] + a[1]); vv[r] = HASV ? stg[jj * WVEC + 320 + row0 + r] : 0.f; }
         f32x2 w[8], bb[8], kd[8];
 #pragma unroll
-        for (int i = 0; i < 4; ++i) { const f32x4 t0 = *(const f32x4*)(base + i * 4), t1 = *(const f32x4*)(base + 128 + i * 4), t2 = *(const f32x4*)(base + 192 + i * 4);
+        for (int i = 0; i < 4; ++i) { const f32x4 t0 = *(const f32x4*)(base + i * 4), t1 = *(const f32x4*)(base + 128 + i * 4);
             w[2 * i] = (f32x2){t0[0], t0[1]}; w[2 * i + 1] = (f32x2){t0[2], t0[3]}; bb[2 * i] = (f32x2){t1[0], t1[1]}; bb[2 * i + 1] = (f32x2){t1[2], t1[3]};
-            kd[2 * i] = (f32x2){t2[0], t2[1]}; kd[2 * i + 1] = (f32x2){t2[2], t2[3]}; }
+            if (HASV) { const f32x4 t2 = *(const f32x4*)(base + 192 + i * 4); kd[2 * i] = (f32x2){t2[0], t2[1]}; kd[2 * i + 1] = (f32x2){t2[2], t2[3]}; } }
 #pragma unroll
         for (int r = 0; r < R; ++r) { const f32x2 v2 = (f32x2){vv[r], vv[r]}, n2 = (f32x2){nsa[r], nsa[r]};
 #pragma unroll
-            for (int i = 0; i < 8; ++i) { const f32x2 t = __builtin_elementwise_fma(n2, bb[i], v2 * kd[i]); s[r][i] = __builtin_elementwise_fma(s[r][i], w[i], t); } }
+            for (int i = 0; i < 8; ++i) { const f32x2 t = HASV ? __builtin_elementwise_fma(n2, bb[i], v2 * kd[i]) : n2 * bb[i]; s[r][i] = __builtin_elementwise_fma(s[r][i], w[i], t); } }
         if (WITH_Y) {
             f32x2 rr[8];
 #pragma unroll
@@ -599,10 +623,10 @@
                     v += cr[pp] * (pr * br - pi * bi) - ci[pp] * (pr * bi + pi * br); }
                 KT[i] = v; }
         }
-        norm_rows(H, IN(I_NORM1) + L * 1024, modl, modc, 0, 1024, HN, 0, tid, bid);
+        norm_rows(H, IN(I_NORM1) + L * 1024, modl, modc, 0, 1024, HN, 0, tid, bid, L > 0 ? (const float*)(ws + X_RT) : nullptr, 11, MODV + ((L > 0 ? L - 1 : 0) * 2 + 1) * 6144 + 5120);
     } break;
     case 1: {
-        GemmArgs g{HN, (const bf16_t*)(ws + W_INA), 1024, 1024, 1024}; StaticOrder S; S.init(TOK, 3584, bid);
+        GemmArgs g{HN, (const bf16_t*)(ws + W_INA), 1024, 1024, 1024}; StaticOrder S; S.init(TOK, 3584, bid, 1024);
         gemm_phase(lds, g, S, EpiZ{ZA, ZB}, tid);
     } break;
     case 2: {
@@ -648,10 +672,10 @@
         }
     } break;
     case 3: {
-        { GemmArgs g{XC, (const bf16_t*)(ws + W_LRU), 512, 512, 512}; StaticOrder S; S.init(TOK, 2048, bid);
+        { GemmArgs g{XC, (const bf16_t*)(ws + W_LRU), 512, 512, 512}; StaticOrder S; S.init(TOK, 2048, bid, 512);
           gemm_phase(lds, g, S, EpiLruGate{XC, LA, LU, IN(I_BA) + L * 1024, IN(I_BX) + L * 1024, IN(I_LAM) + L * 1024}, tid); }
         asm volatile("" : "+v"(tid));
-        { GemmArgs g{A5, (const bf16_t*)(ws + W_S5E), 512, 256, 256}; S5Order S; S.init(248, bid);
+        { GemmArgs g{A5, (const bf16_t*)(ws + W_S5E), 512, 256, 256}; S5Order S; S.init(248, bid, 256);
           gemm_phase(lds, g, S, EpiS5E{S5E}, tid); }
     } break;
     case 4: {
@@ -692,7 +716,7 @@
                 UNR for (int j = 0; j < 13; ++j) { a[j] = CA[(dir * 260 + c0 + j) * 512 + ch]; b[j] = CB[(dir * 260 + c0 + j) * 512 + ch]; }
                 UNR for (int j = 0; j < 13; ++j) { HIN[(dir * 260 + c0 + j) * 512 + ch] = h; h = __expf(a[j]) * h + b[j]; } } }
         __syncthreads(); asm volatile("" : "+v"(tid));
-        { GemmArgs g{A5, (const bf16_t*)(ws + W_S5Y), 512, 512, 512}; S5Order S; S.init(254, bid);
+        { GemmArgs g{A5, (const bf16_t*)(ws + W_S5Y), 512, 512, 512}; S5Order S; S.init(254, bid, 512);
           gemm_phase(lds, g, S, EpiS5Y{ZA, XC, IN(I_S5D) + L * 512}, tid); }
     } break;
     case 6: {
@@ -708,7 +732,7 @@
                 UNR for (int j = 0; j < 16; ++j) { const int tk = ct * 64 + 63 - j0 - j; const size_t o = (size_t)tk * 512 + ch;
                     h = __expf(la[j]) * h + uu[j]; YA[o] = f2bf(gelu_t(ga[j]) * (hf[j] + h)); } } }
         __syncthreads(); asm volatile("" : "+v"(tid));
-        { GemmArgs g{XC, (const bf16_t*)(ws + W_GLU), 512, 512, 512}; StaticOrder S; S.init(TOK, 512, bid);
+        { GemmArgs g{XC, (const bf16_t*)(ws + W_GLU), 512, 512, 512}; StaticOrder S; S.init(TOK, 512, bid, 512);
           gemm_phase(lds, g, S, EpiGlu{XC, YC, IN(I_BGLU) + L * 512}, tid); }
     } break;
     case 7: {
@@ -723,7 +747,7 @@
             st8bf(LORAA + (size_t)tk * 384 + q, o); }
     } break;
     case 8: {
-        GemmArgs g{LORAA, (const bf16_t*)(ws + W_LORA), 384, 384, 384}; StaticOrder S; S.init(TOK, 2560, bid);
+        GemmArgs g{LORAA, (const bf16_t*)(ws + W_LORA), 384, 384, 384}; StaticOrder S; S.init(TOK, 2560, bid, 384);
         gemm_phase(lds, g, S, EpiLora{LW, IC, GG, IN(I_W0) + L * 1024, IN(I_A0) + L * 1024}, tid);
     } break;
     case 9: {
@@ -739,7 +763,8 @@
                 __syncthreads();
                 wkv_stage_all(sm, ZB, LW, IC, mur, muk, muv, kkwv, kawv, hd >> 3, hd & 7, (t4 * 4) % WNC, sc, wid, lane);
                 __syncthreads();
-                wkv_steps<4, true>(s, sm + q * WSC * WVEC, sy + q * WSC * 128 + half * 64, 128, WSC, row0, half == 0, sub);
+                if (half == 0) wkv_steps<4, true, true>(s, sm + q * WSC * WVEC, sy + q * WSC * 128, 128, WSC, row0, sub);
+                else wkv_steps<4, true, false>(s, sm + q * WSC * WVEC, sy + q * WSC * 128 + 64, 128, WSC, row0, sub);
                 __syncthreads();
                 { const int dir = hd >> 3, head = hd & 7; bf16_t* YD = dir == 0 ? YB : YD1;
                   for (int e = tid; e < 4 * WSC * 128; e += NTHR) { const int qq = e / (WSC * 128), jj = (e >> 7) % WSC, rw = e & 127, tk = tok_of(dir, ((t4 * 4) % WNC + qq) * WCH + sc * WSC + jj);
@@ -778,10 +803,14 @@
                 *(f32x4*)(sm + t * 64 + i8) = (f32x4){v8[0], v8[1], v8[2], v8[3]}; *(f32x4*)(sm + t * 64 + i8 + 4) = (f32x4){v8[4], v8[5], v8[6], v8[7]}; }
             __syncthreads();
             bf16_t* YD = dir == 0 ? YB : YD1;
-            for (int t = wid; t < WCH; t += 8) { const size_t o = (size_t)tok_of(dir, c * WCH + t) * 512 + head * 64 + lane;
-                float a0 = bf2f(YD[o]), a1 = 0.f, a2 = 0.f, a3 = 0.f; const float* rt = sm + t * 64;
-                UNR for (int i = 0; i < 64; i += 4) { const f32x4 r4 = *(const f32x4*)(rt + i); a0 = fmaf(sc_[i], r4[0], a0); a1 = fmaf(sc_[i + 1], r4[1], a1); a2 = fmaf(sc_[i + 2], r4[2], a2); a3 = fmaf(sc_[i + 3], r4[3], a3); }
-                YD[o] = f2bf((a0 + a1) + (a2 + a3)); }
+            for (int t0 = wid; t0 < WCH; t0 += 8 * 5) {
+                float yl[5]; size_t oo[5];
+                UNR for (int u = 0; u < 5; ++u) { const int t = t0 + u * 8; oo[u] = (size_t)tok_of(dir, c * WCH + (t < WCH ? t : 0)) * 512 + head * 64 + lane; yl[u] = bf2f(YD[oo[u]]); }
+                UNR for (int u = 0; u < 5; ++u) { const int t = t0 + u * 8; if (t < WCH) {
+                    float a0 = yl[u], a1 = 0.f, a2 = 0.f, a3 = 0.f; const float* rt = sm + t * 64;
+                    UNR for (int i = 0; i < 64; i += 4) { const f32x4 r4 = *(const f32x4*)(rt + i); a0 = fmaf(sc_[i], r4[0], a0); a1 = fmaf(sc_[i + 1], r4[1], a1); a2 = fmaf(sc_[i + 2], r4[2], a2); a3 = fmaf(sc_[i + 3], r4[3], a3); }
+                    YD[oo[u]] = f2bf((a0 + a1) + (a2 + a3)); } }
+            }
         }
     } break;
     case 12: {
@@ -812,10 +841,10 @@
         conv_T(IN(I_WOUT) + (size_t)L * 1024 * 1024, 1024, (bf16_t*)(ws + W_OUT), 1024, 1024, MapOff{0}, sm, 192, tid, bid);
         conv_T(IN(I_WFIN) + (size_t)L * 1024 * 5632, 5632, (bf16_t*)(ws + W_FIN), 5632, 1024, MapFfn(), sm, 0, tid, bid);
         conv_T(IN(I_WFOUT) + (size_t)L * 2816 * 1024, 1024, (bf16_t*)(ws + W_FOUT), 1024, 2816, MapOff{0}, sm, 128, tid, bid);
-        norm_rows(H, IN(I_NORM1) + L * 1024, modl, modc, 0, 1024, HN, row0, tid, bid);
+        norm_rows(H, IN(I_NORM1) + L * 1024, modl, modc, 0, 1024, HN, row0, tid, bid, nullptr, 0, nullptr);
     } break;
     case 13: {
-        GemmArgs g{HN + (size_t)row0 * 1024, (const bf16_t*)(ws + W_INZG), 1024, 1024, 1024}; StaticOrder S; S.init(Mrows, 3072, bid);
+        GemmArgs g{HN + (size_t)row0 * 1024, (const bf16_t*)(ws + W_INZG), 1024, 1024, 1024}; StaticOrder S; S.init(Mrows, 3072, bid, 1024);
         gemm_phase(lds, g, S, EpiZg{ZG, row0}, tid);
     } break;
     case 14: {
@@ -823,19 +852,19 @@
         gemm_phase(lds, g, S, EpiMerge1{ZG, MM, row0}, tid);
     } break;
     case 15: {
-        GemmArgs g{MM + (size_t)row0 * 1024, (const bf16_t*)(ws + W_OUT), 1024, 1024, 1024}; StaticOrder S; S.init(Mrows, 1024, bid);
-        gemm_phase(lds, g, S, EpiRes{H, modl + 2048, modc + 2048, row0}, tid);
+        GemmArgs g{MM, (const bf16_t*)(ws + W_OUT), 1024, 1024, 1024}; ResOrder S; S.init(last ? 0 : 16, bid, 1024);
+        gemm_phase(lds, g, S, EpiRes{H, modl + 2048, modc + 2048, 0, (float*)(ws + X_RT)}, tid);
     } break;
     case 16: {
-        norm_rows(H, IN(I_NORM2) + L * 1024, modl, modc, 3072, 4096, HN, row0, tid, bid);
+        norm_rows(H, IN(I_NORM2) + L * 1024, modl, modc, 3072, 4096, HN, row0, tid, bid, last ? nullptr : (const float*)(ws + X_RT), 4, modc + 2048);
     } break;
     case 17: {
-        GemmArgs g{HN + (size_t)row0 * 1024, (const bf16_t*)(ws + W_FIN), 1024, 1024, 1024}; StaticOrder S; S.init(Mrows, 5632, bid);
+        GemmArgs g{HN + (size_t)row0 * 1024, (const bf16_t*)(ws + W_FIN), 1024, 1024, 1024}; StaticOrder S; S.init(Mrows, 5632, bid, 1024);
         gemm_phase(lds, g, S, EpiFfn{ACT, row0}, tid);
     } break;
     case 18: {
-        GemmArgs g{ACT + (size_t)row0 * 2816, (const bf16_t*)(ws + W_FOUT), 2816, 2816, 2816}; StaticOrder S; S.init(Mrows, 1024, bid);
-        gemm_phase(lds, g, S, EpiRes{H, modl + 5120, modc + 5120, row0}, tid);
+        GemmArgs g{ACT, (const bf16_t*)(ws + W_FOUT), 2816, 2816, 2816}; ResOrder S; S.init(last ? 0 : 44, bid, 2816);
+        gemm_phase(lds, g, S, EpiRes{H, modl + 5120, modc + 5120, 0, (float*)(ws + X_RT)}, tid);
     } break;
     }
 }
```

After: 9.096 ms. -3.5%, faster.
